# Kernel tuning notes

Hardware: AMD Instinct MI355X
Metric: run time of the kernel (lower is better)

## Reference

```python
"""Hybrid parallel-head-group trunk for a latent diffusion / flow-matching generator.

Each layer: macaron half-step SwiGLU -> parallel token mixers -> macaron half-step SwiGLU,
every sub-layer sandwich-normed (RMSNorm before and after) and adaLN-modulated
(shift / scale / gate from SiLU(c) for latent tokens, SiLU(c_ctx) for context tokens).
The token-mixing sub-layer uses ONE combined input projection whose columns are split
into four head groups: bidirectional RG-LRU, multi-head latent attention, differential
attention and windowed GQA with sink logits; group outputs are concatenated into ONE
output projection. Context tokens form an un-noised prefix processed by the same weights;
context reads only context, latent tokens read context + latent.

Inputs:  x (BATCH, SEQ, D_MODEL), c (BATCH, D_MODEL), ctx (BATCH, CTX_LEN, D_MODEL),
         c_ctx (D_MODEL,), per-layer parameters stacked over a leading DEPTH axis.
Output:  latent stream (BATCH, SEQ, D_MODEL).
"""
import math
import jax, jax.numpy as jnp
from jax import lax

D_MODEL = 2048
BATCH = 4
SEQ = 2048
DEPTH = 4

GRID_W = 64
CTX_LEN = 256
HEAD_DIM = 64
D_MIX = D_MODEL
N_GROUPS = 4
GROUP_W = D_MIX // N_GROUPS
LRU_HEADS = GROUP_W // HEAD_DIM
LRU_BLOCK = GROUP_W // LRU_HEADS
LRU_CONV = 4
LRU_C = 8.0
MLA_HEADS = 8
MLA_NOPE = 64
MLA_ROPE = 32
MLA_V = GROUP_W // MLA_HEADS
MLA_Q_RANK = 384
MLA_KV_RANK = 256
DIFF_HEADS = 4
DIFF_D = 64
DIFF_V = GROUP_W // DIFF_HEADS
GQA_Q_HEADS = GROUP_W // HEAD_DIM
GQA_KV_HEADS = 2
GQA_GROUP = GQA_Q_HEADS // GQA_KV_HEADS
WINDOW = 128
D_FF = 5632
MACARON_WEIGHT = 0.5
ROPE_BASE = 10000.0
Q_BLOCK = 128
RMS_EPS = 1e-6
NEG_INF = -1e30
N_MOD = 9

COLS_LRU = 2 * GROUP_W
COLS_MLA = MLA_Q_RANK + MLA_KV_RANK + MLA_ROPE
COLS_DIFF = 2 * DIFF_HEADS * 2 * DIFF_D + DIFF_HEADS * DIFF_V
COLS_GQA = (GQA_Q_HEADS + 2 * GQA_KV_HEADS) * HEAD_DIM
N_IN = COLS_LRU + COLS_MLA + COLS_DIFF + COLS_GQA
IN_SPLITS = (COLS_LRU, COLS_LRU + COLS_MLA, COLS_LRU + COLS_MLA + COLS_DIFF)


F32 = jnp.float32


def rmsnorm(x, g):
    xf = x.astype(F32)
    y = xf * lax.rsqrt(jnp.mean(xf * xf, axis=-1, keepdims=True) + RMS_EPS)
    return (y * g.astype(F32)).astype(x.dtype)


def axial_rope_tables(rows, rot_dim):
    row = jnp.repeat(jnp.arange(rows, dtype=F32), GRID_W)
    col = jnp.tile(jnp.arange(GRID_W, dtype=F32), rows)
    per_axis = rot_dim // 2
    inv = ROPE_BASE ** (-jnp.arange(0, per_axis, 2, dtype=F32) / per_axis)
    ang = jnp.concatenate([row[:, None] * inv, col[:, None] * inv], axis=-1)
    return jnp.cos(ang), jnp.sin(ang)


def apply_rope(x, cos, sin):
    half = x.shape[-1] // 2
    xf = x.astype(F32)
    x1, x2 = xf[..., :half], xf[..., half:]
    c = cos[None, :, None, :]
    s = sin[None, :, None, :]
    return jnp.concatenate([x1 * c - x2 * s, x1 * s + x2 * c], axis=-1).astype(x.dtype)


def modulation(cvec, w_mod, b_mod):
    m = jax.nn.silu(cvec) @ w_mod + b_mod
    return jnp.split(m, N_MOD, axis=-1)


def sublayer_in(x, g_pre, shift, scale):
    return rmsnorm(x, g_pre) * (1 + scale) + shift


def sublayer_out(x, y, g_post, gate, weight):
    return x + weight * gate * rmsnorm(y, g_post)


def swiglu(h, w_in, w_out):
    g, u = jnp.split(h @ w_in, 2, axis=-1)
    return (jax.nn.silu(g) * u) @ w_out


def ffn_sublayer(x, mods, g_pre, g_post, w_in, w_out):
    shift, scale, gate = mods
    h = sublayer_in(x, g_pre, shift, scale)
    return sublayer_out(x, swiglu(h, w_in, w_out), g_post, gate, MACARON_WEIGHT)


def merge_heads(y):
    return y.reshape(y.shape[:2] + (GROUP_W,))


def blockwise(fn, q):
    bsz, n = q.shape[:2]
    nb = n // Q_BLOCK
    qb = jnp.moveaxis(q.reshape((bsz, nb, Q_BLOCK) + q.shape[2:]), 1, 0)
    out = jnp.moveaxis(lax.map(fn, qb), 0, 1)
    return out.reshape((bsz, n) + out.shape[3:])


def softmax_attend(q, k, v, scale):
    s = jnp.einsum('bqhd,bkhd->bhqk', q, k).astype(F32) * scale
    p = jax.nn.softmax(s, axis=-1).astype(v.dtype)
    return jnp.einsum('bhqk,bkhe->bqhe', p, v)


def diff_attend(q, k, v, lam, scale):
    s = jnp.einsum('bqhjd,bkhjd->bhjqk', q, k).astype(F32) * scale
    p = jax.nn.softmax(s, axis=-1)
    w = (p[:, :, 0] - lam * p[:, :, 1]).astype(v.dtype)
    return jnp.einsum('bhqk,bkhe->bqhe', w, v)


def sink_softmax(s, sink):
    col = jnp.broadcast_to(sink, s.shape[:-1] + (1,))
    return jax.nn.softmax(jnp.concatenate([col, s], axis=-1), axis=-1)[..., 1:]


def depthwise_conv_centred(u, w, b):
    y = lax.conv_general_dilated(
        u, w[:, None, :].astype(u.dtype), window_strides=(1,),
        padding=[(LRU_CONV // 2, LRU_CONV - 1 - LRU_CONV // 2)],
        dimension_numbers=('NWC', 'WIO', 'NWC'), feature_group_count=u.shape[-1])
    return y + b.astype(u.dtype)


def rglru_coeffs(u, w_g, b_g, lam):
    bsz, n, ch = u.shape
    ub = u.reshape(bsz, n, LRU_HEADS, LRU_BLOCK)
    g = jnp.einsum('bnhi,ghij->gbnhj', ub, w_g.astype(F32)).reshape(2, bsz, n, ch)
    g = g + b_g.astype(F32)[:, None, None, :]
    r = jax.nn.sigmoid(g[0])
    i = jax.nn.sigmoid(g[1])
    log_a = -LRU_C * r * jax.nn.softplus(-lam.astype(F32))
    a = jnp.exp(log_a)
    return a, jnp.sqrt(-jnp.expm1(2.0 * log_a)) * (i * u)


def linear_scan(a, b, reverse):
    def combine(p, q):
        return p[0] * q[0], q[0] * p[1] + q[1]
    return lax.associative_scan(combine, (a, b), reverse=reverse, axis=1)[1]


def rglru_mixer(cols_lat, cols_ctx, conv_w, conv_b, w_gates, b_gates, lam, ctx_out):
    xb_l, gate_l = jnp.split(cols_lat, 2, axis=-1)
    xb_c, gate_c = jnp.split(cols_ctx, 2, axis=-1)
    u_l = depthwise_conv_centred(xb_l, conv_w, conv_b).astype(F32)
    u_c = depthwise_conv_centred(xb_c, conv_w, conv_b).astype(F32)
    h_lat, h_ctx = [], []
    for d, rev in enumerate((False, True)):
        a_c, b_c = rglru_coeffs(u_c, w_gates[d], b_gates[d], lam[d])
        hc = linear_scan(a_c, b_c, rev)
        h0 = hc[:, 0] if rev else hc[:, -1]
        a_l, b_l = rglru_coeffs(u_l, w_gates[d], b_gates[d], lam[d])
        first = -1 if rev else 0
        b_l = b_l.at[:, first].add(a_l[:, first] * h0)
        h_lat.append(linear_scan(a_l, b_l, rev))
        h_ctx.append(hc)
    y_lat = ((h_lat[0] + h_lat[1]) * jax.nn.gelu(gate_l.astype(F32))).astype(cols_lat.dtype)
    y_ctx = None
    if ctx_out:
        y_ctx = ((h_ctx[0] + h_ctx[1]) * jax.nn.gelu(gate_c.astype(F32))).astype(cols_ctx.dtype)
    return y_lat, y_ctx


def mla_queries(cols, q_norm, w_qb, rope):
    bsz, n, _ = cols.shape
    q = (rmsnorm(cols[..., :MLA_Q_RANK], q_norm) @ w_qb).reshape(bsz, n, MLA_HEADS, MLA_NOPE + MLA_ROPE)
    if rope is None:
        return q
    return jnp.concatenate([q[..., :MLA_NOPE], apply_rope(q[..., MLA_NOPE:], *rope)], axis=-1)


def mla_keys_values(cols, kv_norm, w_kvb, rope):
    bsz, n, _ = cols.shape
    ckv = cols[..., MLA_Q_RANK:MLA_Q_RANK + MLA_KV_RANK]
    k_rope = cols[..., MLA_Q_RANK + MLA_KV_RANK:][:, :, None, :]
    if rope is not None:
        k_rope = apply_rope(k_rope, *rope)
    kv = (rmsnorm(ckv, kv_norm) @ w_kvb).reshape(bsz, n, MLA_HEADS, MLA_NOPE + MLA_V)
    k = jnp.concatenate([kv[..., :MLA_NOPE],
                         jnp.broadcast_to(k_rope, (bsz, n, MLA_HEADS, MLA_ROPE))], axis=-1)
    return k, kv[..., MLA_NOPE:]


def mla_mixer(cols_lat, cols_ctx, q_norm, w_qb, kv_norm, w_kvb, rope, ctx_out):
    scale = (MLA_NOPE + MLA_ROPE) ** -0.5
    k_c, v_c = mla_keys_values(cols_ctx, kv_norm, w_kvb, None)
    k_l, v_l = mla_keys_values(cols_lat, kv_norm, w_kvb, rope)
    k_all = jnp.concatenate([k_c, k_l], axis=1)
    v_all = jnp.concatenate([v_c, v_l], axis=1)
    q_l = mla_queries(cols_lat, q_norm, w_qb, rope)
    y_lat = merge_heads(blockwise(lambda qi: softmax_attend(qi, k_all, v_all, scale), q_l))
    y_ctx = None
    if ctx_out:
        q_c = mla_queries(cols_ctx, q_norm, w_qb, None)
        y_ctx = merge_heads(softmax_attend(q_c, k_c, v_c, scale))
    return y_lat, y_ctx


def diff_project(cols, rope):
    bsz, n, _ = cols.shape
    qk = DIFF_HEADS * 2 * DIFF_D
    q = cols[..., :qk].reshape(bsz, n, 2 * DIFF_HEADS, DIFF_D)
    k = cols[..., qk:2 * qk].reshape(bsz, n, 2 * DIFF_HEADS, DIFF_D)
    v = cols[..., 2 * qk:].reshape(bsz, n, DIFF_HEADS, DIFF_V)
    if rope is not None:
        q = apply_rope(q, *rope)
        k = apply_rope(k, *rope)
    shape5 = (bsz, n, DIFF_HEADS, 2, DIFF_D)
    return q.reshape(shape5), k.reshape(shape5), v


def diff_mixer(cols_lat, cols_ctx, lam_vecs, norm_g, lam_init, rope, ctx_out):
    lv = lam_vecs.astype(F32)
    lam = jnp.exp(jnp.sum(lv[0] * lv[1])) - jnp.exp(jnp.sum(lv[2] * lv[3])) + lam_init
    scale = DIFF_D ** -0.5
    q_l, k_l, v_l = diff_project(cols_lat, rope)
    q_c, k_c, v_c = diff_project(cols_ctx, None)
    k_all = jnp.concatenate([k_c, k_l], axis=1)
    v_all = jnp.concatenate([v_c, v_l], axis=1)

    def finish(o):
        return merge_heads(rmsnorm(o, norm_g) * (1.0 - lam_init))

    y_lat = finish(blockwise(lambda qi: diff_attend(qi, k_all, v_all, lam, scale), q_l))
    y_ctx = finish(diff_attend(q_c, k_c, v_c, lam, scale)) if ctx_out else None
    return y_lat, y_ctx


def gqa_project(cols, rope):
    bsz, n, _ = cols.shape
    nq = GQA_Q_HEADS * HEAD_DIM
    nk = GQA_KV_HEADS * HEAD_DIM
    q = cols[..., :nq].reshape(bsz, n, GQA_Q_HEADS, HEAD_DIM)
    k = cols[..., nq:nq + nk].reshape(bsz, n, GQA_KV_HEADS, HEAD_DIM)
    v = cols[..., nq + nk:].reshape(bsz, n, GQA_KV_HEADS, HEAD_DIM)
    if rope is not None:
        q = apply_rope(q, *rope)
        k = apply_rope(k, *rope)
    return q.reshape(bsz, n, GQA_KV_HEADS, GQA_GROUP, HEAD_DIM), k, v


def gqa_window_attend(q, k, v, kc, vc, sink, scale):
    bsz, n, hk, grp, d = q.shape
    nb = n // WINDOW
    qb = q.reshape(bsz, nb, WINDOW, hk, grp, d)

    def band(t):
        tp = jnp.pad(t, ((0, 0), (WINDOW, WINDOW), (0, 0), (0, 0)))
        tp = tp.reshape(bsz, nb + 2, WINDOW, hk, t.shape[-1])
        return jnp.concatenate([tp[:, :-2], tp[:, 1:-1], tp[:, 2:]], axis=2)

    kb, vb = band(k), band(v)
    s_loc = jnp.einsum('bnqhgd,bnkhd->bnhgqk', qb, kb).astype(F32) * scale
    qpos = jnp.arange(nb)[:, None] * WINDOW + jnp.arange(WINDOW)[None, :]
    kpos = (jnp.arange(nb)[:, None] - 1) * WINDOW + jnp.arange(3 * WINDOW)[None, :]
    rel = kpos[:, None, :] - qpos[:, :, None]
    valid = (jnp.abs(rel) <= WINDOW) & (kpos[:, None, :] >= 0) & (kpos[:, None, :] < n)
    s_loc = jnp.where(valid[None, :, None, None], s_loc, NEG_INF)
    s_ctx = jnp.einsum('bnqhgd,bkhd->bnhgqk', qb, kc).astype(F32) * scale
    m = kc.shape[1]
    p = sink_softmax(jnp.concatenate([s_ctx, s_loc], axis=-1), sink)
    p_ctx = p[..., :m].astype(v.dtype)
    p_loc = p[..., m:].astype(v.dtype)
    o = (jnp.einsum('bnhgqk,bkhd->bnqhgd', p_ctx, vc)
         + jnp.einsum('bnhgqk,bnkhd->bnqhgd', p_loc, vb))
    return o.reshape(bsz, n, GROUP_W)


def gqa_mixer(cols_lat, cols_ctx, sink_logits, rope, ctx_out):
    scale = HEAD_DIM ** -0.5
    sink = sink_logits.astype(F32).reshape(GQA_KV_HEADS, GQA_GROUP)[:, :, None, None]
    q_l, k_l, v_l = gqa_project(cols_lat, rope)
    q_c, k_c, v_c = gqa_project(cols_ctx, None)
    y_lat = gqa_window_attend(q_l, k_l, v_l, k_c, v_c, sink, scale)
    y_ctx = None
    if ctx_out:
        s = jnp.einsum('bqhgd,bkhd->bhgqk', q_c, k_c).astype(F32) * scale
        p = sink_softmax(s, sink).astype(v_c.dtype)
        o = jnp.einsum('bhgqk,bkhd->bqhgd', p, v_c)
        y_ctx = o.reshape(o.shape[0], o.shape[1], GROUP_W)
    return y_lat, y_ctx


def parallel_mixers(h_lat, h_ctx, w_in, w_out, lru_conv_w, lru_conv_b, lru_w_gates, lru_b_gates,
                    lru_lambda, mla_q_norm, mla_w_qb, mla_kv_norm, mla_w_kvb, diff_lambda, diff_norm,
                    diff_lambda_init, gqa_sink, rope_hd, rope_mla, ctx_out):
    a_l, b_l, c_l, d_l = jnp.split(h_lat @ w_in, list(IN_SPLITS), axis=-1)
    a_c, b_c, c_c, d_c = jnp.split(h_ctx @ w_in, list(IN_SPLITS), axis=-1)
    ya = rglru_mixer(a_l, a_c, lru_conv_w, lru_conv_b, lru_w_gates, lru_b_gates, lru_lambda, ctx_out)
    yb = mla_mixer(b_l, b_c, mla_q_norm, mla_w_qb, mla_kv_norm, mla_w_kvb, rope_mla, ctx_out)
    yc = diff_mixer(c_l, c_c, diff_lambda, diff_norm, diff_lambda_init, rope_hd, ctx_out)
    yd = gqa_mixer(d_l, d_c, gqa_sink, rope_hd, ctx_out)
    y_lat = jnp.concatenate([ya[0], yb[0], yc[0], yd[0]], axis=-1) @ w_out
    y_ctx = None
    if ctx_out:
        y_ctx = jnp.concatenate([ya[1], yb[1], yc[1], yd[1]], axis=-1) @ w_out
    return y_lat, y_ctx


def setup_inputs(seed: int = 0) -> dict:
    key = jax.random.key(seed)
    ks = jax.random.split(key, 24)
    L, D = DEPTH, D_MODEL

    def nrm(k, shape, fan_in, gain=1.0):
        return jax.random.normal(k, shape, F32) * (gain * fan_in ** -0.5)

    def gain(k, shape):
        return 1.0 + 0.05 * jax.random.normal(k, shape, F32)

    u = jax.random.uniform(ks[14], (L, 2, GROUP_W), F32, 0.9, 0.999)
    s = u ** (1.0 / LRU_C)
    lru_lambda = jnp.log(s) - jnp.log1p(-s)
    return {
        "x": jax.random.normal(ks[0], (BATCH, SEQ, D), F32),
        "c": jax.random.normal(ks[1], (BATCH, D), F32),
        "ctx": jax.random.normal(ks[2], (BATCH, CTX_LEN, D), F32),
        "c_ctx": jax.random.normal(ks[3], (D,), F32),
        "w_mod": nrm(ks[4], (L, D, N_MOD * D), D, 0.5),
        "b_mod": 0.02 * jax.random.normal(ks[5], (L, N_MOD * D), F32),
        "norm_g": gain(ks[6], (L, 6, D)),
        "ffn_w_in": nrm(ks[7], (L, 2, D, 2 * D_FF), D),
        "ffn_w_out": nrm(ks[8], (L, 2, D_FF, D), D_FF),
        "w_in": nrm(ks[9], (L, D, N_IN), D),
        "w_out": nrm(ks[10], (L, D_MIX, D), D_MIX),
        "lru_conv_w": nrm(ks[11], (L, LRU_CONV, GROUP_W), LRU_CONV),
        "lru_conv_b": 0.02 * jax.random.normal(ks[12], (L, GROUP_W), F32),
        "lru_w_gates": nrm(ks[13], (L, 2, 2, LRU_HEADS, LRU_BLOCK, LRU_BLOCK), LRU_BLOCK),
        "lru_b_gates": 0.02 * jax.random.normal(ks[15], (L, 2, 2, GROUP_W), F32),
        "lru_lambda": lru_lambda,
        "mla_q_norm": gain(ks[16], (L, MLA_Q_RANK)),
        "mla_w_qb": nrm(ks[17], (L, MLA_Q_RANK, MLA_HEADS * (MLA_NOPE + MLA_ROPE)), MLA_Q_RANK),
        "mla_kv_norm": gain(ks[18], (L, MLA_KV_RANK)),
        "mla_w_kvb": nrm(ks[19], (L, MLA_KV_RANK, MLA_HEADS * (MLA_NOPE + MLA_V)), MLA_KV_RANK),
        "diff_lambda": 0.1 * jax.random.normal(ks[20], (L, 4, DIFF_D), F32),
        "diff_norm": gain(ks[21], (L, DIFF_V)),
        "gqa_sink": 0.5 * jax.random.normal(ks[22], (L, GQA_Q_HEADS), F32),
    }


def reference(x, c, ctx, c_ctx, w_mod, b_mod, norm_g, ffn_w_in, ffn_w_out, w_in, w_out,
              lru_conv_w, lru_conv_b, lru_w_gates, lru_b_gates, lru_lambda,
              mla_q_norm, mla_w_qb, mla_kv_norm, mla_w_kvb, diff_lambda, diff_norm, gqa_sink):
    n = x.shape[1]
    rows = n // GRID_W
    rope_hd = axial_rope_tables(rows, HEAD_DIM)
    rope_mla = axial_rope_tables(rows, MLA_ROPE)
    x_lat, x_ctx = x, ctx
    for layer in range(DEPTH):
        last = layer == DEPTH - 1
        mod_l = modulation(c[:, None, :], w_mod[layer], b_mod[layer])
        mod_c = modulation(c_ctx[None, None, :], w_mod[layer], b_mod[layer])
        g = norm_g[layer]
        lam_init = 0.8 - 0.6 * math.exp(-0.3 * layer)
        x_lat = ffn_sublayer(x_lat, mod_l[0:3], g[0], g[1], ffn_w_in[layer, 0], ffn_w_out[layer, 0])
        x_ctx = ffn_sublayer(x_ctx, mod_c[0:3], g[0], g[1], ffn_w_in[layer, 0], ffn_w_out[layer, 0])
        h_lat = sublayer_in(x_lat, g[2], mod_l[3], mod_l[4])
        h_ctx = sublayer_in(x_ctx, g[2], mod_c[3], mod_c[4])
        y_lat, y_ctx = parallel_mixers(
            h_lat, h_ctx, w_in[layer], w_out[layer], lru_conv_w[layer], lru_conv_b[layer],
            lru_w_gates[layer], lru_b_gates[layer], lru_lambda[layer], mla_q_norm[layer],
            mla_w_qb[layer], mla_kv_norm[layer], mla_w_kvb[layer], diff_lambda[layer],
            diff_norm[layer], lam_init, gqa_sink[layer], rope_hd, rope_mla, not last)
        x_lat = sublayer_out(x_lat, y_lat, g[3], mod_l[5], 1.0)
        if not last:
            x_ctx = sublayer_out(x_ctx, y_ctx, g[3], mod_c[5], 1.0)
            x_ctx = ffn_sublayer(x_ctx, mod_c[6:9], g[4], g[5], ffn_w_in[layer, 1], ffn_w_out[layer, 1])
        x_lat = ffn_sublayer(x_lat, mod_l[6:9], g[4], g[5], ffn_w_in[layer, 1], ffn_w_out[layer, 1])
    return x_lat
```

## Files before the change

kernel.hip:

```cpp
#include <hip/hip_runtime.h>
#include <cstdio>
#include <cstdint>
__device__ __forceinline__ int opq_s(int x) { asm volatile("" : "+s"(x)); return x; }
__device__ __forceinline__ unsigned char* opq_p(unsigned char* x) { asm volatile("" : "+s"(x)); return x; }
__device__ __forceinline__ int tid_opaque() { int t = (int)threadIdx.x; asm volatile("" : "+v"(t)); return t; }
namespace pg8 {
#define PG8_LAS __attribute__((address_space(3)))
typedef unsigned short bf16_t;
typedef short bf16x8 __attribute__((ext_vector_type(8)));
typedef float f32x4 __attribute__((ext_vector_type(4)));
typedef unsigned u32x4 __attribute__((ext_vector_type(4)));
constexpr int BM = 256, BK = 64, HALF = 128, HTB = HALF * BK * 2  , STAGE_BYTES = 8 * HTB, NXCD = 8, WGM = 8;

__host__ __device__ __forceinline__ int lds_byte(int r, int c) { const int st = (r >> 4) * 2 + (c >> 5), rr = r & 15, cc = c & 31, ob = rr * 64 + cc * 2; return st * 1024 + (ob ^ (((ob >> 9) & 1) << 5)); }
__host__ __device__ __forceinline__ void stage_rc(int b, int& R, int& C) { const int st = b / 1024, sb = b % 1024, swz = sb ^ (((sb >> 9) & 1) << 5); R = (st >> 1) * 16 + swz / 64; C = (st & 1) * 32 + (swz % 64) / 2; }
__host__ __device__ __forceinline__ int perm32(int rho) { const int n = rho >> 4, i = rho & 15; return 8 * (i >> 2) + 4 * n + (i & 3); }

struct Unit { int pm, pn; };
struct Gemm { const bf16_t* A; const bf16_t* Bt; int M, N, K, ld; };

struct StaticOrder {
    int nM, nN, nwg, G, c;
    __host__ __device__ void init(int M, int N, int G_, int c_) { nM = M / BM; nN = N / BM; nwg = nM * nN; G = G_; c = c_; }
    __host__ __device__ bool next(int i, Unit& u) const {
        const long L = (long)i * G + c; if (L >= nwg) return false;
        int wgid = (int)L; { const int q = nwg / NXCD, r = nwg % NXCD, xcd = wgid % NXCD, off = wgid / NXCD; wgid = (xcd < r ? xcd * (q + 1) : r * (q + 1) + (xcd - r) * q) + off; }
        const int nig = WGM * nN, gid = wgid / nig, fm = gid * WGM, gsz = (nM - fm) < WGM ? (nM - fm) : WGM;
        u.pm = fm + ((wgid % nig) % gsz); u.pn = (wgid % nig) / gsz; return true;
    }
    __device__ __forceinline__ void a_ready(const Unit&) const {}
    __device__ __forceinline__ void done(const Unit&) const {}
};

__device__ __forceinline__ unsigned cvt_pk_bf16(float lo, float hi) { unsigned r; asm volatile("v_cvt_pk_bf16_f32 %0, %1, %2" : "=v"(r) : "v"(lo), "v"(hi)); return r; }
typedef float f32x2 __attribute__((ext_vector_type(2)));
}
namespace pg8 {
template <class Epi, class Sched, bool ALIGN_EPI = false, bool SP2 = false>
__device__ __forceinline__ void gemm_phase(PG8_LAS unsigned char* lds, const Gemm g, const Sched& S, const Epi& E) {
    const int tid = tid_opaque(), wid = __builtin_amdgcn_readfirstlane(tid >> 6), lane = tid & 63, wr = wid >> 2, wc = wid & 3, fr = lane & 15, fq = lane >> 4;
    const int K = g.ld, nt = g.K / BK;
    unsigned voffA[2], voffB[2];
#pragma unroll
    for (int i = 0; i < 2; ++i) { int R, C; stage_rc(tid * 16 + i * 8192, R, C); const int Rb = Epi::PERM ? ((R & ~31) + perm32(R & 31)) : R;
        voffA[i] = (unsigned)(R * K + C) * 2u; voffB[i] = (unsigned)(Rb * K + C) * 2u; }
    const size_t kstep = (size_t)(BK * 2);
    const size_t hstep = (size_t)HALF * K * 2;
    const size_t tstep = 2 * hstep;
    const unsigned ldsw = (unsigned)wid * 1024u;
    const int aoff = lds_byte(wr * 64 + fr, fq * 8), boff = lds_byte(wc * 32 + fr, fq * 8);
#define PG8_SA(b, h) (((b) * 2 + (h)) * HTB)
#define PG8_SB(b, h) ((4 + (b) * 2 + (h)) * HTB)
#define PG8_STAGE(bufoff, gbase, voff) do { _Pragma("unroll") for (int _i = 0; _i < 2; ++_i) \
        __builtin_amdgcn_global_load_lds((const unsigned*)((const char*)(gbase) + (voff)[_i]), (PG8_LAS unsigned*)(lds + (bufoff) + ldsw + _i * 8192), 16, 0, 0); } while (0)
#define PG8_LDA(dst, b, h) do { _Pragma("unroll") for (int m = 0; m < 4; ++m) _Pragma("unroll") for (int k = 0; k < 2; ++k) dst[m][k] = *(const PG8_LAS bf16x8*)(lds + PG8_SA(b, h) + aoff + m * 2048 + k * 1024); } while (0)
#define PG8_LDB(dst, b, h) do { _Pragma("unroll") for (int n = 0; n < 2; ++n) _Pragma("unroll") for (int k = 0; k < 2; ++k) dst[n][k] = *(const PG8_LAS bf16x8*)(lds + PG8_SB(b, h) + boff + n * 2048 + k * 1024); } while (0)
#define PG8_MMA(ai, bj, At, Bt) do { __builtin_amdgcn_s_setprio(1); _Pragma("unroll") for (int m = 0; m < 4; ++m) _Pragma("unroll") for (int n = 0; n < 2; ++n) _Pragma("unroll") for (int k = 0; k < 2; ++k) \
        acc[ai][bj][m][n] = __builtin_amdgcn_mfma_f32_16x16x32_bf16(Bt[n][k], At[m][k], acc[ai][bj][m][n], 0, 0, 0); __builtin_amdgcn_s_setprio(0); } while (0)
#define PG8_WAIT_V(n) asm volatile("s_waitcnt vmcnt(" #n ")" ::: "memory")
#define PG8_WAIT_L(n) asm volatile("s_waitcnt lgkmcnt(" #n ")" ::: "memory")
#define PG8_BAR __builtin_amdgcn_s_barrier()
#define PG8_SCHED __builtin_amdgcn_sched_barrier(0)
    Unit cur, nxt; int ui = 0;
    if (!S.next(0, cur)) return;
    f32x4 acc[2][2][4][2];
#pragma unroll
    for (int a = 0; a < 2; ++a)
#pragma unroll
        for (int b = 0; b < 2; ++b)
#pragma unroll
            for (int m = 0; m < 4; ++m)
#pragma unroll
                for (int n = 0; n < 2; ++n) acc[a][b][m][n] = (f32x4){0.f, 0.f, 0.f, 0.f};
    bf16x8 At[4][2], B0[2][2], B1[2][2];
    const char* cA = (const char*)g.A + (size_t)cur.pm * tstep; const char* cB = (const char*)g.Bt + (size_t)cur.pn * tstep;
    S.a_ready(cur);
    if constexpr (SP2) {
        PG8_STAGE(PG8_SB(0, 0), cB, voffB); PG8_STAGE(PG8_SB(0, 1), cB + hstep, voffB); PG8_STAGE(PG8_SA(0, 0), cA, voffA); PG8_STAGE(PG8_SA(0, 1), cA + hstep, voffA);
        if (wr == 1) PG8_BAR;
        PG8_WAIT_V(2); PG8_BAR;
        PG8_STAGE(PG8_SB(1, 0), cB + kstep, voffB); PG8_STAGE(PG8_SA(1, 0), cA + kstep, voffA); PG8_STAGE(PG8_SB(1, 1), cB + hstep + kstep, voffB);
        PG8_WAIT_V(6); PG8_BAR;
    } else {
        PG8_STAGE(PG8_SB(0, 0), cB, voffB); PG8_STAGE(PG8_SA(0, 0), cA, voffA); PG8_STAGE(PG8_SB(0, 1), cB + hstep, voffB); PG8_STAGE(PG8_SA(0, 1), cA + hstep, voffA);
        if (wr == 1) PG8_BAR;
        PG8_WAIT_V(4); PG8_BAR;
        PG8_STAGE(PG8_SB(1, 0), cB + kstep, voffB); PG8_STAGE(PG8_SA(1, 0), cA + kstep, voffA); PG8_STAGE(PG8_SB(1, 1), cB + hstep + kstep, voffB);
        PG8_WAIT_V(6); PG8_BAR;
    }
    for (;;) {
        const bool has_next = S.next(ui + 1, nxt);
        const char* nA = has_next ? (const char*)g.A + (size_t)nxt.pm * tstep : cA; const char* nB = has_next ? (const char*)g.Bt + (size_t)nxt.pn * tstep : cB;
        for (int t = 0; t < nt; t += 2) {
            const bool last = (t == nt - 2);
            const char* a1 = cA + (size_t)(t + 1) * kstep;
            const char* a2 = last ? nA : cA + (size_t)(t + 2) * kstep; const char* b2 = last ? nB : cB + (size_t)(t + 2) * kstep;
            const char* a3 = a2 + kstep; const char* b3 = b2 + kstep;
            if (last && has_next) S.a_ready(nxt);
            if constexpr (SP2) {
            PG8_LDB(B0, 0, 0); PG8_LDB(B1, 0, 1); PG8_SCHED; PG8_LDA(At, 0, 0); PG8_STAGE(PG8_SA(1, 1), a1 + hstep, voffA);
            PG8_WAIT_V(8); PG8_WAIT_L(0); PG8_BAR; PG8_MMA(0, 0, At, B0); PG8_MMA(0, 1, At, B1); PG8_BAR; PG8_SCHED;
            PG8_LDA(At, 0, 1); PG8_STAGE(PG8_SB(0, 0), b2, voffB); PG8_STAGE(PG8_SB(0, 1), b2 + hstep, voffB); PG8_STAGE(PG8_SA(0, 0), a2, voffA);
            PG8_WAIT_V(8); PG8_WAIT_L(0); PG8_BAR; PG8_MMA(1, 0, At, B0); PG8_MMA(1, 1, At, B1); PG8_BAR; PG8_SCHED;
            PG8_LDB(B0, 1, 0); PG8_LDB(B1, 1, 1); PG8_SCHED; PG8_LDA(At, 1, 0); PG8_STAGE(PG8_SA(0, 1), a2 + hstep, voffA);
            PG8_WAIT_V(8); PG8_WAIT_L(0); PG8_BAR; PG8_MMA(0, 0, At, B0); PG8_MMA(0, 1, At, B1); PG8_BAR; PG8_SCHED;
            PG8_LDA(At, 1, 1); PG8_STAGE(PG8_SB(1, 0), b3, voffB); PG8_STAGE(PG8_SB(1, 1), b3 + hstep, voffB); PG8_STAGE(PG8_SA(1, 0), a3, voffA);
            PG8_WAIT_V(8); PG8_WAIT_L(0); PG8_BAR; PG8_MMA(1, 0, At, B0); PG8_MMA(1, 1, At, B1); PG8_BAR; PG8_SCHED;
            } else {
            PG8_LDB(B0, 0, 0); PG8_SCHED; PG8_LDA(At, 0, 0); PG8_STAGE(PG8_SA(1, 1), a1 + hstep, voffA);
            PG8_WAIT_L(8); PG8_BAR; PG8_WAIT_L(0); PG8_MMA(0, 0, At, B0); PG8_BAR; PG8_SCHED;
            PG8_LDB(B1, 0, 1); PG8_STAGE(PG8_SB(0, 0), b2, voffB);
            PG8_BAR; PG8_WAIT_L(0); PG8_MMA(0, 1, At, B1); PG8_BAR;
            PG8_LDA(At, 0, 1); PG8_STAGE(PG8_SA(0, 0), a2, voffA);
            PG8_BAR; PG8_WAIT_L(0); PG8_MMA(1, 0, At, B0); PG8_BAR; PG8_SCHED;
            PG8_STAGE(PG8_SB(0, 1), b2 + hstep, voffB);
            PG8_WAIT_V(6); PG8_BAR; PG8_MMA(1, 1, At, B1); PG8_BAR;
            PG8_LDB(B0, 1, 0); PG8_SCHED; PG8_LDA(At, 1, 0); PG8_STAGE(PG8_SA(0, 1), a2 + hstep, voffA);
            PG8_WAIT_L(8); PG8_BAR; PG8_WAIT_L(0); PG8_MMA(0, 0, At, B0); PG8_BAR; PG8_SCHED;
            PG8_LDB(B1, 1, 1); PG8_STAGE(PG8_SB(1, 0), b3, voffB);
            PG8_BAR; PG8_WAIT_L(0); PG8_MMA(0, 1, At, B1); PG8_BAR;
            PG8_LDA(At, 1, 1); PG8_STAGE(PG8_SA(1, 0), a3, voffA);
            PG8_BAR; PG8_WAIT_L(0); PG8_MMA(1, 0, At, B0); PG8_BAR; PG8_SCHED;
            PG8_STAGE(PG8_SB(1, 1), b3 + hstep, voffB);
            PG8_WAIT_V(6); PG8_BAR; PG8_MMA(1, 1, At, B1); PG8_BAR;
            }
        }
        if constexpr (ALIGN_EPI) { if (wr == 0) PG8_BAR; }
        if constexpr (!Epi::AFTER_DRAIN) { E(acc, cur, wr, wc, fr, fq); S.done(cur); }
        if (!has_next) break;
#pragma unroll
        for (int a = 0; a < 2; ++a)
#pragma unroll
            for (int b = 0; b < 2; ++b)
#pragma unroll
                for (int m = 0; m < 4; ++m)
#pragma unroll
                    for (int n = 0; n < 2; ++n) acc[a][b][m][n] = (f32x4){0.f, 0.f, 0.f, 0.f};
        cur = nxt; cA = nA; cB = nB; ++ui;
        if constexpr (ALIGN_EPI) { if (wr == 1) PG8_BAR; }
    }
    PG8_WAIT_V(0);
    if constexpr (!ALIGN_EPI) { if (wr == 0) PG8_BAR; }
    PG8_BAR;
    if constexpr (Epi::AFTER_DRAIN) { E.fused(acc, cur, wr, wc, fr, fq, lds, wid, lane); S.done(cur); }
#undef PG8_SA
#undef PG8_SB
#undef PG8_STAGE
#undef PG8_LDA
#undef PG8_LDB
#undef PG8_MMA
#undef PG8_WAIT_V
#undef PG8_WAIT_L
#undef PG8_BAR
#undef PG8_SCHED
}
}

#define GAS __attribute__((address_space(1)))
#define LAS __attribute__((address_space(3)))
typedef unsigned short bf16;
typedef unsigned v4u __attribute__((ext_vector_type(4)));
typedef unsigned v2u __attribute__((ext_vector_type(2)));
typedef float f32x4 __attribute__((ext_vector_type(4)));
typedef float f32x2 __attribute__((ext_vector_type(2)));

constexpr int D = 2048, NB = 4, SEQ = 2048, CTX = 256, PB = 2304, M = NB * PB, DEPTH = 4, DFF = 5632, NIN = 4000, NINP = 4096, NMODC = 9 * D;
constexpr int NT = 512, NW = 8;
constexpr int C_XB = 0, C_GATE = 512, C_MQ = 1024, C_MKV = 1408, C_MKR = 1664, C_DQ = 1696, C_DK = 2208, C_DV = 2720, C_GQ = 3232, C_GK = 3744, C_GV = 3872;

constexpr size_t MiB = 1u << 20;
constexpr size_t WS_CTL = 0;
constexpr size_t WS_MOD = 1 * MiB;
constexpr size_t WS_ROPE = 3 * MiB;
constexpr size_t WS_WFFI = 4 * MiB;
constexpr size_t WS_WFFO = WS_WFFI + 352 * MiB;
constexpr size_t WS_WIN = WS_WFFO + 176 * MiB;
constexpr size_t WS_WOUT = WS_WIN + 64 * MiB;
constexpr size_t WS_WQB = WS_WOUT + 32 * MiB;
constexpr size_t WS_WKVB = WS_WQB + 3 * MiB;
constexpr size_t WS_WG = WS_WKVB + 2 * MiB;
constexpr size_t WS_X = WS_WG + 8 * MiB;
constexpr size_t WS_H = WS_X + 72 * MiB;
constexpr size_t WS_ACT = WS_H + 36 * MiB;
constexpr size_t WS_Y = WS_ACT + 99 * MiB;
constexpr size_t WS_COLS = WS_Y + 72 * MiB;
constexpr size_t WS_U = WS_COLS + 72 * MiB;
constexpr size_t WS_GATES = WS_U + 9 * MiB;
constexpr size_t WS_QN = WS_GATES + 72 * MiB;
constexpr size_t WS_KVN = WS_QN + 7 * MiB;
constexpr size_t WS_QUP = WS_KVN + 5 * MiB;
constexpr size_t WS_KVUP = WS_QUP + 14 * MiB;
constexpr size_t WS_QM = WS_KVUP + 18 * MiB;
constexpr size_t WS_KM = WS_QM + 14 * MiB;
constexpr size_t WS_KMN = WS_KM;
constexpr size_t WS_AB = WS_KM + 14 * MiB;
constexpr size_t WS_HS = WS_AB + 72 * MiB;
constexpr size_t WS_DIFFO = WS_HS + 36 * MiB;
constexpr size_t WS_YMIX = WS_DIFFO + 36 * MiB;
constexpr size_t WS_VTD = WS_YMIX + 36 * MiB;
constexpr size_t WS_VTG = WS_VTD + 9 * MiB;
constexpr size_t WS_VTM = WS_VTG + 3 * MiB;
constexpr size_t WS_SUM = WS_VTM + 9 * MiB;
constexpr size_t WS_YP = WS_SUM + 2 * MiB;
constexpr size_t WS_END = WS_YP + 64 * MiB;

constexpr int LDS_BYTES = 147456;

struct P { const float* in[23]; float* out; unsigned char* ws; };
typedef const __attribute__((address_space(4))) P* KP;
__device__ __forceinline__ P load_P(KP kp) {
#if defined(__HIP_DEVICE_COMPILE__)
    asm volatile("" : "+s"(kp)); P r; for (int i = 0; i < 23; ++i) r.in[i] = kp->in[i]; r.out = kp->out; r.ws = kp->ws; return r;
#else
    (void)kp; return P{};
#endif
}

#define LDS_WAIT() asm volatile("s_waitcnt lgkmcnt(0)" ::: "memory")
__device__ __forceinline__ unsigned f2bf(float f) { unsigned u = __builtin_bit_cast(unsigned, f); return (u + 0x7fffu + ((u >> 16) & 1u)) >> 16; }
__device__ __forceinline__ unsigned pk2(float lo, float hi) { return f2bf(lo) | (f2bf(hi) << 16); }
__device__ __forceinline__ float bf2f(unsigned v) { return __builtin_bit_cast(float, v << 16); }
__device__ __forceinline__ float bflo(unsigned w) { return __builtin_bit_cast(float, w << 16); }
__device__ __forceinline__ float bfhi(unsigned w) { return __builtin_bit_cast(float, w & 0xffff0000u); }
template <int XM> __device__ __forceinline__ float swz_xor(float v) { return __builtin_bit_cast(float, __builtin_amdgcn_ds_swizzle(__builtin_bit_cast(int, v), (XM << 10) | 0x1f)); }
__device__ __forceinline__ void pl32swap(unsigned& a, unsigned& b) { asm volatile("s_nop 1\n\tv_permlane32_swap_b32 %0, %1\n\ts_nop 1" : "+v"(a), "+v"(b)); }
__device__ __forceinline__ float xhalf_sum(float v) { unsigned a = __builtin_bit_cast(unsigned, v), b = a; pl32swap(a, b); return __builtin_bit_cast(float, a) + __builtin_bit_cast(float, b); }
__device__ __forceinline__ float xhalf_max(float v) { unsigned a = __builtin_bit_cast(unsigned, v), b = a; pl32swap(a, b); return fmaxf(__builtin_bit_cast(float, a), __builtin_bit_cast(float, b)); }
__device__ __forceinline__ float wave_sum(float v) {
    v += swz_xor<1>(v); v += swz_xor<2>(v); v += swz_xor<4>(v); v += swz_xor<8>(v); v += swz_xor<16>(v);
    return xhalf_sum(v);
}
__device__ __forceinline__ float sigmoidf_(float x) { return 1.f / (1.f + __expf(-x)); }
__device__ __forceinline__ float siluf_(float x) { return x / (1.f + __expf(-x)); }
__device__ __forceinline__ float gelu_tanh(float x) { const float u = 0.7978845608028654f * (x + 0.044715f * x * x * x); return 0.5f * x * (1.f + tanhf(u)); }

struct TileOrder {
    pg8::StaticOrder so; int latonly;
    __device__ __forceinline__ void init(int nMt, int N, int G, int c, int lat) { so.nM = nMt; so.nN = N / 256; so.nwg = so.nM * so.nN; so.G = G; so.c = c; latonly = lat; }
    __device__ __forceinline__ bool next(int i, pg8::Unit& u) const { if (!so.next(i, u)) return false; if (latonly) u.pm = (u.pm >> 3) * 9 + 1 + (u.pm & 7); return true; }
    __device__ __forceinline__ void a_ready(const pg8::Unit&) const {}
    __device__ __forceinline__ void done(const pg8::Unit&) const {}
};
struct EpiF32 {
    static constexpr bool PERM = false, AFTER_DRAIN = false;
    float* C; int ldc;
    __device__ __forceinline__ void operator()(const f32x4 (&acc)[2][2][4][2], const pg8::Unit& u, int wr, int wc, int fr, int fq) const {
        const int row0 = u.pm * 256 + wr * 64 + fr, col0 = u.pn * 256 + wc * 32 + 4 * fq;
#pragma unroll
        for (int ai = 0; ai < 2; ++ai)
#pragma unroll
            for (int m = 0; m < 4; ++m) { float* rowp = C + (size_t)(row0 + ai * 128 + m * 16) * ldc + col0;
#pragma unroll
                for (int bj = 0; bj < 2; ++bj)
#pragma unroll
                    for (int n = 0; n < 2; ++n) *(f32x4*)(rowp + bj * 128 + n * 16) = acc[ai][bj][m][n]; }
    }
};
struct EpiB16 {
    static constexpr bool PERM = true, AFTER_DRAIN = false;
    bf16* O; int ldc;
    __device__ __forceinline__ void operator()(const f32x4 (&acc)[2][2][4][2], const pg8::Unit& u, int wr, int wc, int fr, int fq) const {
        const int row0 = u.pm * 256 + wr * 64 + fr, col0 = u.pn * 256 + wc * 32 + 8 * fq;
#pragma unroll
        for (int ai = 0; ai < 2; ++ai)
#pragma unroll
            for (int m = 0; m < 4; ++m) { bf16* rowp = O + (size_t)(row0 + ai * 128 + m * 16) * ldc + col0;
#pragma unroll
                for (int bj = 0; bj < 2; ++bj) { const f32x4 v0 = acc[ai][bj][m][0], v1 = acc[ai][bj][m][1];
                    v4u w; w.x = pg8::cvt_pk_bf16(v0[0], v0[1]); w.y = pg8::cvt_pk_bf16(v0[2], v0[3]); w.z = pg8::cvt_pk_bf16(v1[0], v1[1]); w.w = pg8::cvt_pk_bf16(v1[2], v1[3]);
                    *(v4u*)(rowp + bj * 128) = w; } }
    }
};
struct EpiSwiglu {
    static constexpr bool PERM = true, AFTER_DRAIN = false;
    bf16* O; int ldc;
    __device__ __forceinline__ void operator()(const f32x4 (&acc)[2][2][4][2], const pg8::Unit& u, int wr, int wc, int fr, int fq) const {
        const int row0 = u.pm * 256 + wr * 64 + fr, col0 = u.pn * 128 + wc * 32 + 8 * fq;
#pragma unroll
        for (int ai = 0; ai < 2; ++ai)
#pragma unroll
            for (int m = 0; m < 4; ++m) { bf16* rowp = O + (size_t)(row0 + ai * 128 + m * 16) * ldc + col0;
                float r[8];
#pragma unroll
                for (int n = 0; n < 2; ++n)
#pragma unroll
                    for (int e = 0; e < 4; ++e) { const float g = acc[ai][0][m][n][e], uu = acc[ai][1][m][n][e]; r[n * 4 + e] = siluf_(g) * uu; }
                v4u w; w.x = pg8::cvt_pk_bf16(r[0], r[1]); w.y = pg8::cvt_pk_bf16(r[2], r[3]); w.z = pg8::cvt_pk_bf16(r[4], r[5]); w.w = pg8::cvt_pk_bf16(r[6], r[7]);
                *(v4u*)rowp = w; }
    }
};

__device__ __forceinline__ void transpose_item(const float* W, int N, int K, bf16* WT, int k0, int n0, int drow0, LAS float* scr, int lane) {
#pragma unroll 8
    for (int i = 0; i < 32; ++i) { const int kk = 2 * i + (lane >> 5); scr[kk * 33 + (lane & 31)] = W[(size_t)(k0 + kk) * N + n0 + (lane & 31)]; }
    LDS_WAIT(); asm volatile("" ::: "memory");
    const int c = lane & 7;
#pragma unroll
    for (int j = 0; j < 4; ++j) { const int n = (lane >> 3) + 8 * j; const LAS float* s = scr + (8 * c) * 33 + n;
        v4u o; o.x = pk2(s[0 * 33], s[1 * 33]); o.y = pk2(s[2 * 33], s[3 * 33]); o.z = pk2(s[4 * 33], s[5 * 33]); o.w = pk2(s[6 * 33], s[7 * 33]);
        *(v4u*)(WT + (size_t)(drow0 + n) * K + k0 + 8 * c) = o; }
    LDS_WAIT(); asm volatile("" ::: "memory");
}

__device__ __forceinline__ void phase_pro1(const P& p, LAS unsigned char* lds) {
    unsigned char* wsb = opq_p(p.ws);
    const int tid = tid_opaque(), lane = tid & 63, wave = __builtin_amdgcn_readfirstlane(tid >> 6);
    const int G = gridDim.x, blk = blockIdx.x;
    {
        LAS float* sc = (LAS float*)lds;
        LAS float* red = (LAS float*)(lds + 40960);
        const float* c = p.in[1]; const float* cc = p.in[3];
        for (int i = tid; i < 5 * D; i += NT) { const int v = i / D, k = i % D; const float x = v < 4 ? c[v * D + k] : cc[k]; sc[i] = x / (1.f + expf(-x)); }
        __syncthreads();
        const float* wmod = p.in[4]; const float* bmod = p.in[5];
        float* MOD = (float*)(wsb + WS_MOD);
        for (int unit = blk; unit < DEPTH * 288; unit += G) {
            const int l = unit / 288, n0 = (unit % 288) * 64, kq = lane >> 4;
            const float* W = wmod + (size_t)l * D * NMODC + n0 + 4 * (lane & 15);
            float acc[5][4];
#pragma unroll
            for (int v = 0; v < 5; ++v)
#pragma unroll
                for (int e = 0; e < 4; ++e) acc[v][e] = 0.f;
            const int kbase = wave * 256 + kq;
#pragma unroll 4
            for (int i = 0; i < 64; ++i) { const int k = kbase + 4 * i; const f32x4 w = *(const f32x4*)(W + (size_t)k * NMODC);
#pragma unroll
                for (int v = 0; v < 5; ++v) { const float s = sc[v * D + k];
#pragma unroll
                    for (int e = 0; e < 4; ++e) acc[v][e] += s * w[e]; } }
#pragma unroll
            for (int v = 0; v < 5; ++v)
#pragma unroll
                for (int e = 0; e < 4; ++e) { float a = acc[v][e]; a += swz_xor<16>(a); a = xhalf_sum(a); acc[v][e] = a; }
            if (kq == 0) {
#pragma unroll
                for (int v = 0; v < 5; ++v)
#pragma unroll
                    for (int e = 0; e < 4; ++e) red[(wave * 5 + v) * 64 + 4 * (lane & 15) + e] = acc[v][e]; }
            __syncthreads();
            if (tid < 320) { const int v = tid / 64, col = tid % 64; float s = 0.f;
#pragma unroll
                for (int w = 0; w < 8; ++w) s += red[(w * 5 + v) * 64 + col];
                MOD[((size_t)l * 5 + v) * NMODC + n0 + col] = s + bmod[l * NMODC + n0 + col]; }
            __syncthreads();
        }
    }
    __syncthreads();
    {
        LAS float* scr = (LAS float*)(lds + wave * 16384);
        const int gw = wave * G + blk, NGW = NW * G;
        constexpr int I_FI = 32 * 352, I_FO = 88 * 64, I_IN = 32 * 125, I_OUT = 32 * 64, I_QB = 6 * 24, I_KVB = 4 * 32;
        constexpr int T_FI = 8 * I_FI, T_FO = 8 * I_FO, T_IN = 4 * I_IN, T_OUT = 4 * I_OUT, T_QB = 4 * I_QB, T_KVB = 4 * I_KVB;
        constexpr int NITEMS = T_FI + T_FO + T_IN + T_OUT + T_QB + T_KVB;
        for (int it = gw; it < NITEMS; it += NGW) {
            int r = it;
            if (r < T_FI) { const int mat = r / I_FI; r %= I_FI; const int kb = r / 352, nb = r % 352, n0 = nb * 32;
                const int half = n0 / DFF, cc = n0 % DFF, drow0 = (cc / 128) * 256 + half * 128 + (cc % 128);
                transpose_item(p.in[7] + (size_t)mat * D * (2 * DFF), 2 * DFF, D, (bf16*)(wsb + WS_WFFI) + (size_t)mat * (2 * DFF) * D, kb * 64, n0, drow0, scr, lane); continue; }
            r -= T_FI;
            if (r < T_FO) { const int mat = r / I_FO; r %= I_FO; const int kb = r / 64, nb = r % 64;
                transpose_item(p.in[8] + (size_t)mat * DFF * D, D, DFF, (bf16*)(wsb + WS_WFFO) + (size_t)mat * D * DFF, kb * 64, nb * 32, nb * 32, scr, lane); continue; }
            r -= T_FO;
            if (r < T_IN) { const int mat = r / I_IN; r %= I_IN; const int kb = r / 125, nb = r % 125;
                transpose_item(p.in[9] + (size_t)mat * D * NIN, NIN, D, (bf16*)(wsb + WS_WIN) + (size_t)mat * NINP * D, kb * 64, nb * 32, nb * 32, scr, lane); continue; }
            r -= T_IN;
            if (r < T_OUT) { const int mat = r / I_OUT; r %= I_OUT; const int kb = r / 64, nb = r % 64;
                transpose_item(p.in[10] + (size_t)mat * D * D, D, D, (bf16*)(wsb + WS_WOUT) + (size_t)mat * D * D, kb * 64, nb * 32, nb * 32, scr, lane); continue; }
            r -= T_OUT;
            if (r < T_QB) { const int mat = r / I_QB; r %= I_QB; const int kb = r / 24, nb = r % 24;
                transpose_item(p.in[17] + (size_t)mat * 384 * 768, 768, 384, (bf16*)(wsb + WS_WQB) + (size_t)mat * 768 * 384, kb * 64, nb * 32, nb * 32, scr, lane); continue; }
            r -= T_QB;
            { const int mat = r / I_KVB; r %= I_KVB; const int kb = r / 32, nb = r % 32;
                transpose_item(p.in[19] + (size_t)mat * 256 * 1024, 1024, 256, (bf16*)(wsb + WS_WKVB) + (size_t)mat * 1024 * 256, kb * 64, nb * 32, nb * 32, scr, lane); }
        }
    }
    {
        const int gt = blk * NT + tid, NGT = G * NT;
        for (int i = gt; i < DEPTH * 96 * (D / 8); i += NGT) { const int l = i / (96 * (D / 8)), r = i % (96 * (D / 8));
            *(v4u*)((bf16*)(wsb + WS_WIN) + ((size_t)l * NINP + NIN) * D + (size_t)r * 8) = (v4u){0u, 0u, 0u, 0u}; }
        const float* wg = p.in[13];
        for (int i = gt; i < DEPTH * 2048 * 64; i += NGT) { const int l = i / (2048 * 64), r = i % (2048 * 64), np = r / 64, k0 = (r % 64) * 8;
            const int c7 = np & 127, gate = (np >> 7) & 1, chunk = (np >> 8) & 3, dir = np >> 10, ch = chunk * 128 + c7, head = ch >> 6, j = ch & 63;
            v4u o = (v4u){0u, 0u, 0u, 0u};
            if ((k0 >> 6) == head) { const float* src = wg + ((((size_t)l * 2 + dir) * 2 + gate) * 8 + head) * 4096 + (size_t)(k0 & 63) * 64 + j;
                o.x = pk2(src[0], src[64]); o.y = pk2(src[128], src[192]); o.z = pk2(src[256], src[320]); o.w = pk2(src[384], src[448]); }
            *(v4u*)((bf16*)(wsb + WS_WG) + ((size_t)l * 2048 + np) * 512 + k0) = o; }
        float* rope = (float*)(wsb + WS_ROPE);
        for (int i = gt; i < SEQ * 32; i += NGT) { const int t = i / 32, k = i % 32; const float inv = powf(10000.f, -(float)(k & 15) / 16.f);
            const float ang = (k < 16 ? (float)(t / 64) : (float)(t % 64)) * inv; rope[i] = cosf(ang); rope[SEQ * 32 + i] = sinf(ang); }
        for (int i = gt; i < SEQ * 16; i += NGT) { const int t = i / 16, k = i % 16; const float inv = powf(10000.f, -(float)(k & 7) / 8.f);
            const float ang = (k < 8 ? (float)(t / 64) : (float)(t % 64)) * inv; rope[SEQ * 64 + i] = cosf(ang); rope[SEQ * 64 + SEQ * 16 + i] = sinf(ang); }
    }
}

__device__ __forceinline__ float row_rstd(const f32x4 (&v)[8]) {
    float s = 0.f;
#pragma unroll
    for (int j = 0; j < 8; ++j) s += (v[j][0] * v[j][0] + v[j][1] * v[j][1]) + (v[j][2] * v[j][2] + v[j][3] * v[j][3]);
    s = wave_sum(s);
    return 1.0f / sqrtf(s * (1.0f / D) + 1e-6f);
}
__device__ __forceinline__ void store_prenorm(bf16* hrow, int lane, const f32x4 (&v)[8], const float* g, const float* shift, const float* scale) {
    const float rstd = row_rstd(v);
#pragma unroll
    for (int j = 0; j < 8; ++j) { const int idx = lane + 64 * j;
        const f32x4 gg = ((const f32x4*)g)[idx], sh = ((const f32x4*)shift)[idx], sc = ((const f32x4*)scale)[idx];
        const f32x4 o = (v[j] * rstd) * gg * (sc + 1.0f) + sh;
        v2u w; w.x = pk2(o[0], o[1]); w.y = pk2(o[2], o[3]);
        *(v2u*)(hrow + 4 * idx) = w; }
}

__device__ __forceinline__ void phase_pro2(const P& p) {
    unsigned char* wsb = opq_p(p.ws);
    const int tid = tid_opaque(), lane = tid & 63, wave = tid >> 6, G = gridDim.x, blk = blockIdx.x;
    const int gw = wave * G + blk, NGW = NW * G;
    float* X = (float*)(wsb + WS_X); bf16* H = (bf16*)(wsb + WS_H); const float* MOD = (const float*)(wsb + WS_MOD);
    for (int row = gw; row < M; row += NGW) {
        const int b = row / PB, pp = row % PB; const bool isctx = pp < CTX; const int v = isctx ? 4 : b;
        const float* src = isctx ? p.in[2] + ((size_t)b * CTX + pp) * D : p.in[0] + ((size_t)b * SEQ + (pp - CTX)) * D;
        f32x4 xv[8];
#pragma unroll
        for (int j = 0; j < 8; ++j) xv[j] = ((const f32x4*)src)[lane + 64 * j];
#pragma unroll
        for (int j = 0; j < 8; ++j) ((f32x4*)(X + (size_t)row * D))[lane + 64 * j] = xv[j];
        const float* mod = MOD + ((size_t)0 * 5 + v) * NMODC;
        store_prenorm(H + (size_t)row * D, lane, xv, p.in[6] + (size_t)(0 * 6 + 0) * D, mod + 0 * D, mod + 1 * D);
    }
}

__device__ __forceinline__ void phase_post(const P& p, int layer, int s) {
    unsigned char* wsb = opq_p(p.ws);
    layer = opq_s(layer);
    const int tid = tid_opaque(), lane = tid & 63, wave = tid >> 6, G = gridDim.x, blk = blockIdx.x;
    const int gw = wave * G + blk, NGW = NW * G;
    float* X = (float*)(wsb + WS_X); bf16* H = (bf16*)(wsb + WS_H); const float* Y = (const float*)(wsb + WS_Y); const float* MOD = (const float*)(wsb + WS_MOD);
    const bool last = layer == DEPTH - 1, final = last && s == 2, split = !(last && s >= 1);
    const float wgt = (s == 1) ? 1.0f : 0.5f;
    const int l2 = (s < 2) ? layer : layer + 1, s2 = (s < 2) ? s + 1 : 0;
    for (int row = gw; row < M; row += NGW) {
        const int b = row / PB, pp = row % PB; const bool isctx = pp < CTX; const int v = isctx ? 4 : b;
        if (last && s >= 1 && isctx) continue;
        f32x4 yv[8], xv[8];
        if (split && row >= 8192) { const float* yp = (const float*)(wsb + WS_YP) + (size_t)(row - 8192) * D;
#pragma unroll
            for (int j = 0; j < 8; ++j) { f32x4 a = ((const f32x4*)yp)[lane + 64 * j];
#pragma unroll
                for (int sl = 1; sl < 8; ++sl) a += ((const f32x4*)(yp + (size_t)sl * 1024 * 2048))[lane + 64 * j];
                yv[j] = a; } }
        else {
#pragma unroll
            for (int j = 0; j < 8; ++j) yv[j] = ((const f32x4*)(Y + (size_t)row * D))[lane + 64 * j]; }
#pragma unroll
        for (int j = 0; j < 8; ++j) xv[j] = ((const f32x4*)(X + (size_t)row * D))[lane + 64 * j];
        const float rstd = row_rstd(yv);
        const float* gate = MOD + ((size_t)layer * 5 + v) * NMODC + (size_t)(3 * s + 2) * D;
        const float* gpost = p.in[6] + (size_t)(layer * 6 + 2 * s + 1) * D;
        float* dst = final ? p.out + ((size_t)b * SEQ + (pp - CTX)) * D : X + (size_t)row * D;
#pragma unroll
        for (int j = 0; j < 8; ++j) { const int idx = lane + 64 * j; const f32x4 ga = ((const f32x4*)gate)[idx], gp = ((const f32x4*)gpost)[idx];
            xv[j] = xv[j] + (ga * wgt) * ((yv[j] * rstd) * gp);
            ((f32x4*)dst)[idx] = xv[j]; }
        if (!final) { const float* mod = MOD + ((size_t)l2 * 5 + v) * NMODC;
            store_prenorm(H + (size_t)row * D, lane, xv, p.in[6] + (size_t)(l2 * 6 + 2 * s2) * D, mod + (size_t)(3 * s2) * D, mod + (size_t)(3 * s2 + 1) * D); }
    }
}

template <class Epi>
__device__ __forceinline__ void run_gemm(LAS unsigned char* lds, const bf16* A, const bf16* Bt, int nMt, int N, int K, int latonly, int coff, const Epi& E) {
    pg8::Gemm g{A, Bt, M, N, K, K};
    TileOrder S; S.init(nMt, N, (int)gridDim.x, (int)((blockIdx.x + coff) % gridDim.x), latonly);
    pg8::gemm_phase<Epi, TileOrder, true, true>(lds, g, S, E);
}
struct OneUnit { int pm, pn;
    __device__ __forceinline__ bool next(int i, pg8::Unit& u) const { if (i != 0) return false; u.pm = pm; u.pn = pn; return true; }
    __device__ __forceinline__ void a_ready(const pg8::Unit&) const {}
    __device__ __forceinline__ void done(const pg8::Unit&) const {}
};
__device__ __forceinline__ void run_gemm_n2048_split(LAS unsigned char* lds, const bf16* A, const bf16* Bt, int K, float* Y, float* YP) {
    { EpiF32 E{Y, D}; run_gemm(lds, A, Bt, 32, D, K, 0, 0, E); }
    __syncthreads();
    const int nkt = K / 64;
    for (int L = blockIdx.x; L < 256; L += gridDim.x) {
        const int s = L & 7, tile = L >> 3, pm = 32 + (tile >> 3), pn = tile & 7;
        const int per = nkt >> 3, odd = per & 1;
        const int kt0 = per * s + (odd ? (s & 1) : 0), nk = odd ? per + 1 - 2 * (s & 1) : per;
        pg8::Gemm g{A + (size_t)kt0 * 64, Bt + (size_t)kt0 * 64, M, D, nk * 64, K};
        OneUnit S{pm, pn};
        EpiF32 E{YP + (ptrdiff_t)s * (1024 * 2048) - (ptrdiff_t)(32 * 256) * 2048, D};
        pg8::gemm_phase<EpiF32, OneUnit, true, true>(lds, g, S, E);
        __syncthreads();
    }
}
__device__ __forceinline__ void phase_ffn_in(const P& p, LAS unsigned char* lds, int layer, int which) {
    unsigned char* wsb = opq_p(p.ws);
    layer = opq_s(layer);
    const bool lat = (layer == DEPTH - 1) && which == 1;
    EpiSwiglu E{(bf16*)(wsb + WS_ACT), DFF};
    run_gemm(lds, (const bf16*)(wsb + WS_H), (const bf16*)(wsb + WS_WFFI) + (size_t)(layer * 2 + which) * (2 * DFF) * D, lat ? 32 : 36, 2 * DFF, D, lat, 0, E);
}
__device__ __forceinline__ void phase_ffn_out(const P& p, LAS unsigned char* lds, int layer, int which) {
    unsigned char* wsb = opq_p(p.ws);
    layer = opq_s(layer);
    const bool lat = (layer == DEPTH - 1) && which == 1;
    const bf16* A = (const bf16*)(wsb + WS_ACT); const bf16* Bt = (const bf16*)(wsb + WS_WFFO) + (size_t)(layer * 2 + which) * D * DFF;
    if (lat) { EpiF32 E{(float*)(wsb + WS_Y), D}; run_gemm(lds, A, Bt, 32, D, DFF, 1, 0, E); }
    else run_gemm_n2048_split(lds, A, Bt, DFF, (float*)(wsb + WS_Y), (float*)(wsb + WS_YP));
}
__device__ __forceinline__ void phase_inproj(const P& p, LAS unsigned char* lds, int layer) {
    unsigned char* wsb = opq_p(p.ws);
    layer = opq_s(layer);
    EpiB16 E{(bf16*)(wsb + WS_COLS), NINP};
    run_gemm(lds, (const bf16*)(wsb + WS_H), (const bf16*)(wsb + WS_WIN) + (size_t)layer * NINP * D, 36, NINP, D, 0, 0, E);
}
__device__ __forceinline__ void phase_outproj(const P& p, LAS unsigned char* lds, int layer) {
    unsigned char* wsb = opq_p(p.ws);
    layer = opq_s(layer);
    const bool lat = (layer == DEPTH - 1);
    const bf16* A = (const bf16*)(wsb + WS_YMIX); const bf16* Bt = (const bf16*)(wsb + WS_WOUT) + (size_t)layer * D * D;
    if (lat) { EpiF32 E{(float*)(wsb + WS_Y), D}; run_gemm(lds, A, Bt, 32, D, D, 1, 0, E); }
    else run_gemm_n2048_split(lds, A, Bt, D, (float*)(wsb + WS_Y), (float*)(wsb + WS_YP));
}

__device__ __forceinline__ int lane_fresh() { unsigned ones = ~0u; asm volatile("" : "+s"(ones)); return (int)__builtin_amdgcn_mbcnt_hi(ones, __builtin_amdgcn_mbcnt_lo(ones, 0u)); }
struct EpiLru {
    static constexpr bool PERM = false, AFTER_DRAIN = false;
    f32x2* AB; const bf16* U; const float* bg; const float* lam;
    __device__ __forceinline__ void operator()(const f32x4 (&acc)[2][2][4][2], const pg8::Unit& u, int wr, int wc, int fr, int fq) const {
        { const int ln = lane_fresh(); fr = ln & 15; fq = ln >> 4; }
        const int dir = u.pn >> 2, ch0 = (u.pn & 3) * 128 + wc * 32 + 4 * fq, row0 = u.pm * 256 + wr * 64 + fr;
        float br[2][4], bi[2][4], sp8[2][4];
#pragma unroll
        for (int n = 0; n < 2; ++n)
#pragma unroll
            for (int e = 0; e < 4; ++e) { const int ch = ch0 + 16 * n + e; br[n][e] = bg[(dir * 2 + 0) * 512 + ch]; bi[n][e] = bg[(dir * 2 + 1) * 512 + ch]; const float ee = __expf(-lam[dir * 512 + ch]); sp8[n][e] = 8.0f * (ee < 0.03f ? ee * (1.0f - ee * (0.5f - ee * 0.33333333f)) : __logf(1.0f + ee)); }
#pragma unroll
        for (int ai = 0; ai < 2; ++ai)
#pragma unroll
            for (int m = 0; m < 4; ++m) { const size_t row = (size_t)(row0 + ai * 128 + m * 16);
#pragma unroll
                for (int n = 0; n < 2; ++n) { const v2u uw = *(const v2u*)(U + row * 512 + ch0 + 16 * n);
                    const float uu[4] = {bflo(uw.x), bfhi(uw.x), bflo(uw.y), bfhi(uw.y)};
                    float o[8];
#pragma unroll
                    for (int e = 0; e < 4; ++e) { const float gr = acc[ai][0][m][n][e] + br[n][e], gi = acc[ai][1][m][n][e] + bi[n][e];
                        const float r = __builtin_amdgcn_rcpf(1.f + __expf(-gr)), ig = __builtin_amdgcn_rcpf(1.f + __expf(-gi));
                        const float log_a = -r * sp8[n][e], x2 = 2.0f * log_a;
                        const float om = x2 > -0.1f ? -x2 * (1.0f + x2 * (0.5f + x2 * (0.16666667f + x2 * 0.041666667f))) : 1.0f - __expf(x2);
                        o[2 * e] = __expf(log_a); o[2 * e + 1] = __builtin_amdgcn_sqrtf(om) * (ig * uu[e]); }
                    f32x4* dst = (f32x4*)(AB + ((size_t)dir * M + row) * 512 + ch0 + 16 * n);
                    dst[0] = (f32x4){o[0], o[1], o[2], o[3]}; dst[1] = (f32x4){o[4], o[5], o[6], o[7]}; } }
    }
};
struct EpiKvup {
    static constexpr bool PERM = true, AFTER_DRAIN = false;
    bf16* KMN; bf16* VTM;
    __device__ __forceinline__ void operator()(const f32x4 (&acc)[2][2][4][2], const pg8::Unit& u, int wr, int wc, int fr, int fq) const {
        { const int ln = lane_fresh(); fr = ln & 15; fq = ln >> 4; }
        const int row0 = u.pm * 256 + wr * 64 + fr, b = u.pm / 9, p0 = (u.pm % 9) * 256 + wr * 64 + fr;
#pragma unroll
        for (int ai = 0; ai < 2; ++ai)
#pragma unroll
            for (int m = 0; m < 4; ++m) { const size_t row = (size_t)(row0 + ai * 128 + m * 16); const int pp = p0 + ai * 128 + m * 16;
#pragma unroll
                for (int bj = 0; bj < 2; ++bj) { const int h = 2 * u.pn + bj; const f32x4 v0 = acc[ai][bj][m][0], v1 = acc[ai][bj][m][1];
                    if (wc < 2) { v4u w; w.x = pg8::cvt_pk_bf16(v0[0], v0[1]); w.y = pg8::cvt_pk_bf16(v0[2], v0[3]); w.z = pg8::cvt_pk_bf16(v1[0], v1[1]); w.w = pg8::cvt_pk_bf16(v1[2], v1[3]);
                        *(v4u*)(KMN + row * 512 + h * 64 + wc * 32 + 8 * fq) = w; }
                    else { bf16* vt = VTM + ((size_t)b * 512 + h * 64 + (wc - 2) * 32 + 8 * fq) * PB + pp;
                        vt[0 * (size_t)PB] = (bf16)f2bf(v0[0]); vt[1 * (size_t)PB] = (bf16)f2bf(v0[1]); vt[2 * (size_t)PB] = (bf16)f2bf(v0[2]); vt[3 * (size_t)PB] = (bf16)f2bf(v0[3]);
                        vt[4 * (size_t)PB] = (bf16)f2bf(v1[0]); vt[5 * (size_t)PB] = (bf16)f2bf(v1[1]); vt[6 * (size_t)PB] = (bf16)f2bf(v1[2]); vt[7 * (size_t)PB] = (bf16)f2bf(v1[3]); } } }
    }
};
__device__ __forceinline__ void phase_mgemm(const P& p, LAS unsigned char* lds, int layer) {
    unsigned char* wsb = opq_p(p.ws);
    layer = opq_s(layer);
    { EpiB16 E{(bf16*)(wsb + WS_QUP), 768};
      run_gemm(lds, (const bf16*)(wsb + WS_QN), (const bf16*)(wsb + WS_WQB) + (size_t)layer * 768 * 384, 36, 768, 384, 0, 0, E); }
    __syncthreads();
    { EpiKvup E{(bf16*)(wsb + WS_KMN), (bf16*)(wsb + WS_VTM)};
      run_gemm(lds, (const bf16*)(wsb + WS_KVN), (const bf16*)(wsb + WS_WKVB) + (size_t)layer * 1024 * 256, 36, 1024, 256, 0, 148, E); }
    __syncthreads();
    { EpiLru E{(f32x2*)(wsb + WS_AB), (const bf16*)(wsb + WS_U), p.in[14] + (size_t)layer * 2 * 2 * 512, p.in[15] + (size_t)layer * 2 * 512};
      run_gemm(lds, (const bf16*)(wsb + WS_U), (const bf16*)(wsb + WS_WG) + (size_t)layer * 2048 * 512, 36, 2048, 512, 0, 0, E); }
}


__device__ __forceinline__ void transpose_tok_item(const bf16* src, int ss, bf16* dst, LAS unsigned short* scr, int lane) {
#pragma unroll
    for (int i = 0; i < 8; ++i) { const int id = lane + 64 * i, row = id >> 3, ch = id & 7;
        const v4u w = *(const v4u*)(src + (size_t)row * ss + ch * 8);
        LAS unsigned* d = (LAS unsigned*)(scr + row * 66 + ch * 8);
        d[0] = w.x; d[1] = w.y; d[2] = w.z; d[3] = w.w; }
    LDS_WAIT(); asm volatile("" ::: "memory");
#pragma unroll
    for (int i = 0; i < 8; ++i) { const int id = lane + 64 * i, e = id >> 3, ch = id & 7;
        unsigned v[8];
#pragma unroll
        for (int k = 0; k < 8; ++k) v[k] = scr[(ch * 8 + k) * 66 + e];
        v4u w; w.x = v[0] | (v[1] << 16); w.y = v[2] | (v[3] << 16); w.z = v[4] | (v[5] << 16); w.w = v[6] | (v[7] << 16);
        *(v4u*)(dst + (size_t)e * PB + ch * 8) = w; }
    LDS_WAIT(); asm volatile("" ::: "memory");
}
__device__ __forceinline__ void phase_prep(const P& p, LAS unsigned char* lds, int layer) {
    unsigned char* wsb = opq_p(p.ws);
    layer = opq_s(layer);
    const int tid = tid_opaque(), lane = tid & 63, wave = tid >> 6, G = gridDim.x, blk = blockIdx.x;
    const int gw = wave * G + blk, NGW = NW * G;
    bf16* COLS = (bf16*)(wsb + WS_COLS); bf16* U = (bf16*)(wsb + WS_U); bf16* QN = (bf16*)(wsb + WS_QN); bf16* KVN = (bf16*)(wsb + WS_KVN);
    const float* rope = (const float*)(wsb + WS_ROPE);
    const float* cw = p.in[11] + (size_t)layer * 4 * 512; const float* cb = p.in[12] + (size_t)layer * 512;
    const float* qg = p.in[16] + (size_t)layer * 384; const float* kvg = p.in[18] + (size_t)layer * 256;
    auto unpack8 = [](const v4u& w, float (&f)[8]) { f[0] = bflo(w.x); f[1] = bfhi(w.x); f[2] = bflo(w.y); f[3] = bfhi(w.y); f[4] = bflo(w.z); f[5] = bfhi(w.z); f[6] = bflo(w.w); f[7] = bfhi(w.w); };
    auto pack8 = [](const float (&f)[8]) { v4u w; w.x = pk2(f[0], f[1]); w.y = pk2(f[2], f[3]); w.z = pk2(f[4], f[5]); w.w = pk2(f[6], f[7]); return w; };
    for (int row = gw; row < M; row += NGW) {
        const int pp = row % PB; const bool isctx = pp < CTX;
        const int lo = isctx ? 0 : CTX, hi = isctx ? CTX : PB;
        bf16* crow = COLS + (size_t)row * NINP;
        { float acc[8];
          { const f32x4 b0 = *(const f32x4*)(cb + 8 * lane), b1 = *(const f32x4*)(cb + 8 * lane + 4);
            acc[0] = b0[0]; acc[1] = b0[1]; acc[2] = b0[2]; acc[3] = b0[3]; acc[4] = b1[0]; acc[5] = b1[1]; acc[6] = b1[2]; acc[7] = b1[3]; }
#pragma unroll
          for (int j = 0; j < 4; ++j) { const int q = pp + j - 2;
              if (q >= lo && q < hi) { float xv[8]; unpack8(*(const v4u*)(crow + (ptrdiff_t)(j - 2) * NINP + C_XB + 8 * lane), xv);
                  const f32x4 w0 = *(const f32x4*)(cw + j * 512 + 8 * lane), w1 = *(const f32x4*)(cw + j * 512 + 8 * lane + 4);
#pragma unroll
                  for (int e = 0; e < 4; ++e) { acc[e] += w0[e] * xv[e]; acc[4 + e] += w1[e] * xv[4 + e]; } } }
          *(v4u*)(U + (size_t)row * 512 + 8 * lane) = pack8(acc); }
        { float v[8]; float s = 0.f; const int l8 = lane < 48 ? lane : 47;
          unpack8(*(const v4u*)(crow + C_MQ + 8 * l8), v);
          if (lane < 48) {
#pragma unroll
              for (int e = 0; e < 8; ++e) s += v[e] * v[e]; }
          s = wave_sum(s); const float rstd = 1.0f / sqrtf(s * (1.0f / 384.f) + 1e-6f);
          const f32x4 g0 = *(const f32x4*)(qg + 8 * l8), g1 = *(const f32x4*)(qg + 8 * l8 + 4);
#pragma unroll
          for (int e = 0; e < 4; ++e) { v[e] = v[e] * rstd * g0[e]; v[4 + e] = v[4 + e] * rstd * g1[e]; }
          if (lane < 48) *(v4u*)(QN + (size_t)row * 384 + 8 * lane) = pack8(v); }
        { float v[8]; float s = 0.f; const int l8 = lane & 31;
          unpack8(*(const v4u*)(crow + C_MKV + 8 * l8), v);
          if (lane < 32) {
#pragma unroll
              for (int e = 0; e < 8; ++e) s += v[e] * v[e]; }
          s = wave_sum(s); const float rstd = 1.0f / sqrtf(s * (1.0f / 256.f) + 1e-6f);
          const f32x4 g0 = *(const f32x4*)(kvg + 8 * l8), g1 = *(const f32x4*)(kvg + 8 * l8 + 4);
#pragma unroll
          for (int e = 0; e < 4; ++e) { v[e] = v[e] * rstd * g0[e]; v[4 + e] = v[4 + e] * rstd * g1[e]; }
          if (lane < 32) *(v4u*)(KVN + (size_t)row * 256 + 8 * lane) = pack8(v); }
        if (!isctx) { const int t = pp - CTX; const int c = lane & 3, hsub = lane >> 2;
            const float* ct = rope + (size_t)t * 32 + 8 * c; const float* st = ct + SEQ * 32;
            const f32x4 c0 = *(const f32x4*)ct, c1 = *(const f32x4*)(ct + 4), s0 = *(const f32x4*)st, s1 = *(const f32x4*)(st + 4);
            const float cs[8] = {c0[0], c0[1], c0[2], c0[3], c1[0], c1[1], c1[2], c1[3]}, sn[8] = {s0[0], s0[1], s0[2], s0[3], s1[0], s1[1], s1[2], s1[3]};
#pragma unroll
            for (int k = 0; k < 2; ++k) { const int hd = 16 * k + hsub;
                if (hd < 26) { bf16* hp = crow + (hd < 16 ? C_DQ + hd * 64 : C_GQ + (hd - 16) * 64) + 8 * c;
                    float a[8], b[8], o1[8], o2[8]; unpack8(*(const v4u*)hp, a); unpack8(*(const v4u*)(hp + 32), b);
#pragma unroll
                    for (int e = 0; e < 8; ++e) { o1[e] = a[e] * cs[e] - b[e] * sn[e]; o2[e] = a[e] * sn[e] + b[e] * cs[e]; }
                    *(v4u*)hp = pack8(o1); *(v4u*)(hp + 32) = pack8(o2); } }
            if (lane < 2) { const float* ct2 = rope + SEQ * 64 + (size_t)t * 16 + 8 * lane; const float* st2 = ct2 + SEQ * 16;
                const f32x4 d0 = *(const f32x4*)ct2, d1 = *(const f32x4*)(ct2 + 4), e0 = *(const f32x4*)st2, e1 = *(const f32x4*)(st2 + 4);
                const float cs2[8] = {d0[0], d0[1], d0[2], d0[3], d1[0], d1[1], d1[2], d1[3]}, sn2[8] = {e0[0], e0[1], e0[2], e0[3], e1[0], e1[1], e1[2], e1[3]};
                bf16* hp = crow + C_MKR + 8 * lane;
                float a[8], b[8], o1[8], o2[8]; unpack8(*(const v4u*)hp, a); unpack8(*(const v4u*)(hp + 16), b);
#pragma unroll
                for (int e = 0; e < 8; ++e) { o1[e] = a[e] * cs2[e] - b[e] * sn2[e]; o2[e] = a[e] * sn2[e] + b[e] * cs2[e]; }
                *(v4u*)hp = pack8(o1); *(v4u*)(hp + 16) = pack8(o2); }
        }
    }
    { LAS unsigned short* scr = (LAS unsigned short*)(lds + wave * 16384);
      bf16* VTD = (bf16*)(wsb + WS_VTD); bf16* VTG = (bf16*)(wsb + WS_VTG);
      for (int it = gw; it < NB * 36 * 10; it += NGW) { const int b = it / 360, r = it % 360, tb = r / 10, cb = r % 10;
          const bf16* s = COLS + ((size_t)b * PB + tb * 64) * NINP + (cb < 8 ? C_DV + cb * 64 : C_GV + (cb - 8) * 64);
          bf16* d = cb < 8 ? VTD + ((size_t)b * 512 + cb * 64) * PB + tb * 64 : VTG + ((size_t)b * 128 + (cb - 8) * 64) * PB + tb * 64;
          transpose_tok_item(s, NINP, d, scr, lane); } }
}

__device__ __forceinline__ void phase_prep2(const P& p, LAS unsigned char* lds, int layer) {
    unsigned char* wsb = opq_p(p.ws);
    layer = opq_s(layer);
    const int tid = tid_opaque(), lane = tid & 63, wave = tid >> 6, G = gridDim.x, blk = blockIdx.x;
    const int gw = wave * G + blk, NGW = NW * G;
    const bf16* COLS = (const bf16*)(wsb + WS_COLS); const bf16* U = (const bf16*)(wsb + WS_U);
    const bf16* QUP = (const bf16*)(wsb + WS_QUP); const bf16* KVUP = (const bf16*)(wsb + WS_KVUP);
    bf16* QM = (bf16*)(wsb + WS_QM); bf16* KM = (bf16*)(wsb + WS_KM);
    const float* GATES = (const float*)(wsb + WS_GATES); f32x2* AB = (f32x2*)(wsb + WS_AB);
    const float* rope = (const float*)(wsb + WS_ROPE);
    const float* bg = p.in[14] + (size_t)layer * 2 * 2 * 512; const float* lam = p.in[15] + (size_t)layer * 2 * 512;
    for (int row = gw; row < M; row += NGW) {
        const int pp = row % PB; const bool isctx = pp < CTX; const int t = pp - CTX;
#pragma unroll
        for (int j = 0; j < 12; ++j) { const int e = lane + 64 * j, h = e / 96, d = e % 96;
            float qv = bf2f(QUP[(size_t)row * 768 + e]);
            if (d >= 64 && !isctx) { const int i = (d - 64) & 15; const bool second = (d - 64) >= 16;
                const float c = rope[SEQ * 64 + t * 16 + i], sn = rope[SEQ * 64 + SEQ * 16 + t * 16 + i];
                const float x1 = bf2f(QUP[(size_t)row * 768 + h * 96 + 64 + i]), x2 = bf2f(QUP[(size_t)row * 768 + h * 96 + 80 + i]);
                qv = second ? (x1 * sn + x2 * c) : (x1 * c - x2 * sn); }
            QM[(size_t)row * 768 + e] = (bf16)f2bf(qv);
            KM[(size_t)row * 768 + e] = d < 64 ? KVUP[(size_t)row * 1024 + h * 128 + d] : COLS[(size_t)row * NINP + C_MKR + (d - 64)]; }
#pragma unroll
        for (int dir = 0; dir < 2; ++dir)
#pragma unroll
            for (int cblk = 0; cblk < 8; ++cblk) { const int ch = cblk * 64 + lane;
                const float* gp = GATES + (size_t)row * 2048 + ((dir * 4 + (ch >> 7)) * 2) * 128 + (ch & 127);
                const float gr = gp[0] + bg[(dir * 2 + 0) * 512 + ch], gi = gp[128] + bg[(dir * 2 + 1) * 512 + ch];
                const float r = 1.f / (1.f + expf(-gr)), ig = 1.f / (1.f + expf(-gi));
                const float sp = log1pf(expf(-lam[dir * 512 + ch]));
                const float log_a = -8.0f * r * sp, a = expf(log_a);
                const float u = bf2f(U[(size_t)row * 512 + ch]);
                const float bco = sqrtf(-expm1f(2.0f * log_a)) * (ig * u);
                AB[((size_t)dir * M + row) * 512 + ch] = (f32x2){a, bco}; }
    }
    { LAS unsigned short* scr = (LAS unsigned short*)(lds + wave * 16384);
      bf16* VTM = (bf16*)(wsb + WS_VTM);
      for (int it = gw; it < NB * 36 * 8; it += NGW) { const int b = it / 288, r = it % 288, tb = r / 8, hh = r % 8;
          transpose_tok_item(KVUP + ((size_t)b * PB + tb * 64) * 1024 + hh * 128 + 64, 1024, VTM + ((size_t)b * 512 + hh * 64) * PB + tb * 64, scr, lane); } }
}

template <int DQK, int DV, int MODE, bool OUTF32>
__device__ __forceinline__ void naive_attn(const bf16* Q, int qs, const bf16* K, int ks, const bf16* V, int vs, void* O, int os,
                                           int b, int pp0, int lane, float scale, float sink) {
    const size_t rowbase = (size_t)b * PB; const int pp = pp0 + lane;
    float q[DQK], o[DV];
    { const bf16* qr = Q + (rowbase + pp) * qs;
#pragma unroll
      for (int c = 0; c < DQK / 8; ++c) { const v4u w = *(const v4u*)(qr + 8 * c);
          q[8 * c + 0] = bflo(w.x); q[8 * c + 1] = bfhi(w.x); q[8 * c + 2] = bflo(w.y); q[8 * c + 3] = bfhi(w.y);
          q[8 * c + 4] = bflo(w.z); q[8 * c + 5] = bfhi(w.z); q[8 * c + 6] = bflo(w.w); q[8 * c + 7] = bfhi(w.w); } }
    const float sl2 = scale * 1.4426950408889634f;
#pragma unroll
    for (int d = 0; d < DQK; ++d) q[d] *= sl2;
#pragma unroll
    for (int e = 0; e < DV; ++e) o[e] = 0.f;
    float m = (MODE == 1) ? sink * 1.4426950408889634f : -1e30f, l = (MODE == 1) ? 1.f : 0.f;
    const bool isctx = pp0 < CTX; const int t = pp - CTX, t0 = pp0 - CTX;
    for (int seg = 0; seg < 2; ++seg) {
        int k0, k1;
        if (seg == 0) { k0 = 0; k1 = CTX; }
        else { if (isctx) break;
            if (MODE == 0) { k0 = CTX; k1 = PB; }
            else { const int a0 = t0 - 128 < 0 ? 0 : t0 - 128, a1 = t0 + 63 + 128 > SEQ - 1 ? SEQ - 1 : t0 + 63 + 128; k0 = CTX + a0; k1 = CTX + a1 + 1; } }
        for (int key = k0; key < k1; ++key) {
            const bf16* kr = K + (rowbase + key) * ks; const bf16* vr = V + (rowbase + key) * vs;
            asm volatile("" : "+v"(kr)); asm volatile("" : "+v"(vr));
            float s = 0.f;
#pragma unroll
            for (int c = 0; c < DQK / 8; ++c) { const v4u w = *(const v4u*)(kr + 8 * c);
                s += q[8 * c + 0] * bflo(w.x); s += q[8 * c + 1] * bfhi(w.x); s += q[8 * c + 2] * bflo(w.y); s += q[8 * c + 3] * bfhi(w.y);
                s += q[8 * c + 4] * bflo(w.z); s += q[8 * c + 5] * bfhi(w.z); s += q[8 * c + 6] * bflo(w.w); s += q[8 * c + 7] * bfhi(w.w); }
            bool valid = true;
            if (MODE == 1 && seg == 1) { const int rel = (key - CTX) - t; valid = (rel <= 128) && (rel >= -128); }
            if (valid) {
                const float mn = fmaxf(m, s), alpha = exp2f(m - mn), pr = exp2f(s - mn);
                l = l * alpha + pr; m = mn;
#pragma unroll
                for (int c = 0; c < DV / 8; ++c) { const v4u w = *(const v4u*)(vr + 8 * c);
                    o[8 * c + 0] = o[8 * c + 0] * alpha + pr * bflo(w.x); o[8 * c + 1] = o[8 * c + 1] * alpha + pr * bfhi(w.x);
                    o[8 * c + 2] = o[8 * c + 2] * alpha + pr * bflo(w.y); o[8 * c + 3] = o[8 * c + 3] * alpha + pr * bfhi(w.y);
                    o[8 * c + 4] = o[8 * c + 4] * alpha + pr * bflo(w.z); o[8 * c + 5] = o[8 * c + 5] * alpha + pr * bfhi(w.z);
                    o[8 * c + 6] = o[8 * c + 6] * alpha + pr * bflo(w.w); o[8 * c + 7] = o[8 * c + 7] * alpha + pr * bfhi(w.w); }
            }
        }
    }
    const float il = 1.f / l;
    if (OUTF32) { float* orow = (float*)O + (rowbase + pp) * os;
#pragma unroll
        for (int e = 0; e < DV; e += 4) *(f32x4*)(orow + e) = (f32x4){o[e] * il, o[e + 1] * il, o[e + 2] * il, o[e + 3] * il}; }
    else { bf16* orow = (bf16*)O + (rowbase + pp) * os;
#pragma unroll
        for (int e = 0; e < DV; e += 8) { v4u w; w.x = pk2(o[e] * il, o[e + 1] * il); w.y = pk2(o[e + 2] * il, o[e + 3] * il); w.z = pk2(o[e + 4] * il, o[e + 5] * il); w.w = pk2(o[e + 6] * il, o[e + 7] * il);
            *(v4u*)(orow + e) = w; } }
}


typedef short bf16x8 __attribute__((ext_vector_type(8)));
typedef float f32x16 __attribute__((ext_vector_type(16)));
__device__ __forceinline__ int crow16(int r, int hi) { return (r & 3) + 8 * (r >> 2) + 4 * hi; }

typedef __bf16 bf16x2_t __attribute__((ext_vector_type(2)));
__device__ __forceinline__ unsigned cvtpk_s(float lo, float hi) { const f32x2 v = {lo, hi}; const bf16x2_t b = __builtin_convertvector(v, bf16x2_t); return __builtin_bit_cast(unsigned, b); }
template <int DQK, int DV, int MODE, bool OUTF32>
__device__ __forceinline__ void attn_unit(LAS unsigned char* lds, const bf16* Qb, int qs, const bf16* Kb, int ks, const bf16* Kb2, int ks2, const float* ropeq, const bf16* VTb, void* Ob, int os,
                                          int q0, int ntd, float scale, float sink, int tid_in) {
    int tid = tid_in; asm volatile("" : "+v"(tid));
    constexpr int RSK = DQK * 2 + 16, RSV = 136, KBUF = 64 * RSK, VBUF = DV * RSV, CPR = DQK / 8, NKC = 64 * CPR, NVC = DV * 8;
    constexpr int NKI = (NKC + NT - 1) / NT, NVI = NVC / NT, ND0 = DQK / 16, NDB = DV / 32;
    const int lane = tid & 63, wave = __builtin_amdgcn_readfirstlane(tid >> 6), r32 = lane & 31, hi = lane >> 5;
    int ta = 4, ntiles = ntd;
    if (MODE == 1) { if (q0 < CTX) ntiles = 4; else { const int t0 = q0 - CTX; const int lo = t0 - 128 < 0 ? 0 : t0 - 128, hh = t0 + 383 > SEQ - 1 ? SEQ - 1 : t0 + 383; ta = 4 + (lo >> 6); ntiles = 4 + ((hh >> 6) - (lo >> 6) + 1); } }
#define TILE_OF(i) ((MODE == 1 && (i) >= 4) ? ta + (i) - 4 : (i))
    const int qrow = q0 + wave * 32 + r32;
    bf16x8 qf[ND0];
#pragma unroll
    for (int d0 = 0; d0 < ND0; ++d0) qf[d0] = *(const bf16x8*)(Qb + (size_t)qrow * qs + 16 * d0 + 8 * hi);
    if (DQK == 96 && ropeq != nullptr) {
        const float* cs = ropeq + (size_t)(qrow - CTX) * 16 + 8 * hi; const float* sn = cs + SEQ * 16;
        const f32x4 c0 = *(const f32x4*)cs, c1 = *(const f32x4*)(cs + 4), s0 = *(const f32x4*)sn, s1 = *(const f32x4*)(sn + 4);
        float y1[8], y2[8];
#pragma unroll
        for (int j = 0; j < 8; ++j) { const float x1 = bf2f((unsigned short)qf[ND0 - 2][j]), x2 = bf2f((unsigned short)qf[ND0 - 1][j]);
            const float cc = j < 4 ? c0[j] : c1[j - 4], ss = j < 4 ? s0[j] : s1[j - 4];
            y1[j] = x1 * cc - x2 * ss; y2[j] = x1 * ss + x2 * cc; }
        qf[ND0 - 2] = __builtin_bit_cast(bf16x8, (v4u){cvtpk_s(y1[0], y1[1]), cvtpk_s(y1[2], y1[3]), cvtpk_s(y1[4], y1[5]), cvtpk_s(y1[6], y1[7])});
        qf[ND0 - 1] = __builtin_bit_cast(bf16x8, (v4u){cvtpk_s(y2[0], y2[1]), cvtpk_s(y2[2], y2[3]), cvtpk_s(y2[4], y2[5]), cvtpk_s(y2[6], y2[7])});
    }
    f32x16 o[NDB];
#pragma unroll
    for (int db = 0; db < NDB; ++db)
#pragma unroll
        for (int r = 0; r < 16; ++r) o[db][r] = 0.f;
    const float c = scale * 1.4426950408889634f;
    float m = (MODE == 1) ? sink / scale : -1e30f, l = (MODE == 1 && hi == 0) ? 1.f : 0.f;
    v4u kreg[NKI], vreg[NVI];
#pragma unroll
    for (int i_ = 0; i_ < NKI; ++i_) kreg[i_] = (v4u){0u, 0u, 0u, 0u};
#pragma unroll
    for (int i_ = 0; i_ < NVI; ++i_) vreg[i_] = (v4u){0u, 0u, 0u, 0u};
#define LOAD_TILE(tile) do { const int kb_ = (tile) * 64; \
        _Pragma("unroll") for (int i_ = 0; i_ < NKI; ++i_) { const int id_ = tid + NT * i_; if (id_ < NKC) { const int row_ = id_ / CPR, ch_ = id_ % CPR; kreg[i_] = (DQK == 96 && ch_ >= 8) ? *(const v4u*)(Kb2 + (size_t)(kb_ + row_) * ks2 + (ch_ - 8) * 8) : *(const v4u*)(Kb + (size_t)(kb_ + row_) * ks + ch_ * 8); } } \
        _Pragma("unroll") for (int i_ = 0; i_ < NVI; ++i_) { const int id_ = tid + NT * i_, d_ = id_ >> 3, ch_ = id_ & 7; vreg[i_] = *(const v4u*)(VTb + (size_t)d_ * PB + kb_ + ch_ * 8); } } while (0)
#define STORE_TILE(buf) do { \
        _Pragma("unroll") for (int i_ = 0; i_ < NKI; ++i_) { const int id_ = tid + NT * i_; if (id_ < NKC) { const int row_ = id_ / CPR, ch_ = id_ % CPR; *(LAS v4u*)(lds + (buf) * KBUF + row_ * RSK + ch_ * 16) = kreg[i_]; } } \
        _Pragma("unroll") for (int i_ = 0; i_ < NVI; ++i_) { const int id_ = tid + NT * i_, d_ = id_ >> 3, ch_ = id_ & 7; LAS v2u* w_ = (LAS v2u*)(lds + 2 * KBUF + (buf) * VBUF + d_ * RSV + ch_ * 16); \
            w_[0] = (v2u){vreg[i_].x, vreg[i_].y}; w_[1] = (v2u){vreg[i_].z, vreg[i_].w}; } } while (0)
    LOAD_TILE(TILE_OF(0)); STORE_TILE(0); __syncthreads();
    for (int i = 0; i < ntiles; ++i) {
        const int cur = i & 1, tile = TILE_OF(i);
        if (i + 1 < ntiles) LOAD_TILE(TILE_OF(i + 1));
        bool active = true;
        if (MODE == 1 && i >= 4) { const int kt0 = tile * 64 - CTX, qt0 = q0 - CTX + wave * 32; active = (kt0 + 63 >= qt0 - 128) && (kt0 <= qt0 + 31 + 128); }
        if (active) {
            f32x16 p0, p1;
#pragma unroll
            for (int r = 0; r < 16; ++r) { p0[r] = 0.f; p1[r] = 0.f; }
            const LAS unsigned char* kb = lds + cur * KBUF + r32 * RSK + hi * 16;
#pragma unroll
            for (int d0 = 0; d0 < ND0; ++d0) { const bf16x8 k0 = *(const LAS bf16x8*)(kb + d0 * 32), k1 = *(const LAS bf16x8*)(kb + 32 * RSK + d0 * 32);
                p0 = __builtin_amdgcn_mfma_f32_32x32x16_bf16(k0, qf[d0], p0, 0, 0, 0); p1 = __builtin_amdgcn_mfma_f32_32x32x16_bf16(k1, qf[d0], p1, 0, 0, 0); }
            if (MODE == 1 && i >= 4) { const int rel0 = (tile * 64 - CTX) - (qrow - CTX);
#pragma unroll
                for (int r = 0; r < 16; ++r) { const int ra = rel0 + crow16(r, hi), rb = ra + 32;
                    if (ra > 128 || ra < -128) p0[r] = -1e30f; if (rb > 128 || rb < -128) p1[r] = -1e30f; } }
            float mx = fmaxf(p0[0], p1[0]);
#pragma unroll
            for (int r = 1; r < 16; ++r) mx = fmaxf(mx, fmaxf(p0[r], p1[r]));
            mx = xhalf_max(mx);
            const float mn = fmaxf(m, mx), alpha = __builtin_amdgcn_exp2f((m - mn) * c), nmc = -mn * c; m = mn;
            float sum = 0.f;
#pragma unroll
            for (int r = 0; r < 16; ++r) { p0[r] = __builtin_amdgcn_exp2f(fmaf(p0[r], c, nmc)); p1[r] = __builtin_amdgcn_exp2f(fmaf(p1[r], c, nmc)); sum += p0[r] + p1[r]; }
            l = l * alpha + sum;
            if (!__all(alpha == 1.f)) {
#pragma unroll
                for (int db = 0; db < NDB; ++db)
#pragma unroll
                    for (int r = 0; r < 16; ++r) o[db][r] *= alpha; }
            const LAS unsigned char* vb = lds + 2 * KBUF + cur * VBUF + r32 * RSV + hi * 8;
#pragma unroll
            for (int s = 0; s < 4; ++s) { const int rb = (s & 1) * 8;
                v4u pw;
                if (s < 2) { pw.x = cvtpk_s(p0[rb + 0], p0[rb + 1]); pw.y = cvtpk_s(p0[rb + 2], p0[rb + 3]); pw.z = cvtpk_s(p0[rb + 4], p0[rb + 5]); pw.w = cvtpk_s(p0[rb + 6], p0[rb + 7]); }
                else       { pw.x = cvtpk_s(p1[rb + 0], p1[rb + 1]); pw.y = cvtpk_s(p1[rb + 2], p1[rb + 3]); pw.z = cvtpk_s(p1[rb + 4], p1[rb + 5]); pw.w = cvtpk_s(p1[rb + 6], p1[rb + 7]); }
                const bf16x8 pf = __builtin_bit_cast(bf16x8, pw);
#pragma unroll
                for (int db = 0; db < NDB; ++db) { const LAS unsigned char* vp = vb + db * 32 * RSV + s * 32;
                    const v2u a0 = *(const LAS v2u*)(vp), a1 = *(const LAS v2u*)(vp + 16);
                    const bf16x8 vf = __builtin_bit_cast(bf16x8, (v4u){a0.x, a0.y, a1.x, a1.y});
                    o[db] = __builtin_amdgcn_mfma_f32_32x32x16_bf16(vf, pf, o[db], 0, 0, 0); }
                __builtin_amdgcn_sched_barrier(0); }
        }
        if (i + 1 < ntiles) STORE_TILE(cur ^ 1);
        __syncthreads();
    }
#undef LOAD_TILE
#undef STORE_TILE
#undef TILE_OF
    l = xhalf_sum(l);
    const float il = 1.f / l;
#pragma unroll
    for (int db = 0; db < NDB; ++db)
#pragma unroll
        for (int rr = 0; rr < 4; ++rr) { const int d = 32 * db + 8 * rr + 4 * hi;
            const float a = o[db][4 * rr] * il, b = o[db][4 * rr + 1] * il, cc = o[db][4 * rr + 2] * il, dd = o[db][4 * rr + 3] * il;
            if (OUTF32) *(f32x4*)((float*)Ob + (size_t)qrow * os + d) = (f32x4){a, b, cc, dd};
            else *(v2u*)((bf16*)Ob + (size_t)qrow * os + d) = (v2u){cvtpk_s(a, b), cvtpk_s(cc, dd)}; }
}

__device__ __forceinline__ void phase_att(const P& p, LAS unsigned char* lds, int layer) {
    unsigned char* wsb = opq_p(p.ws);
    layer = opq_s(layer);
    const int tid = tid_opaque(), lane = tid & 63, wave = __builtin_amdgcn_readfirstlane(tid >> 6), G = gridDim.x, blk = blockIdx.x;
    const int gw = wave * G + blk;
    const bool last = layer == DEPTH - 1;
    const bf16* COLS = (const bf16*)(wsb + WS_COLS);
    const bf16* QUP = (const bf16*)(wsb + WS_QUP); const bf16* KMN = (const bf16*)(wsb + WS_KMN);
    const bf16* VTD = (const bf16*)(wsb + WS_VTD); const bf16* VTG = (const bf16*)(wsb + WS_VTG); const bf16* VTM = (const bf16*)(wsb + WS_VTM);
    bf16* YMIX = (bf16*)(wsb + WS_YMIX); float* DIFFO = (float*)(wsb + WS_DIFFO);
    const f32x2* AB = (const f32x2*)(wsb + WS_AB);
    { f32x2* SUM = (f32x2*)(wsb + WS_SUM);
      for (int it = gw; it < NB * 2 * 36 * 8; it += NW * G) { const int g = it & 7, c = (it >> 3) % 36, dir = (it / 288) & 1, b = it / 576, ch = g * 64 + lane;
          const f32x2* ab = AB + ((size_t)dir * M + (size_t)b * PB + c * 64) * 512 + ch;
          float A = 1.f, H = 0.f;
          if (dir == 0) {
#pragma unroll 16
              for (int q = 0; q < 64; ++q) { const f32x2 cf = ab[(size_t)q * 512]; H = cf.x * H + cf.y; A *= cf.x; }
          } else {
#pragma unroll 16
              for (int q = 63; q >= 0; --q) { const f32x2 cf = ab[(size_t)q * 512]; H = cf.x * H + cf.y; A *= cf.x; }
          }
          const int ord = dir == 0 ? c : (c <= 3 ? 3 - c : 39 - c);
          SUM[(((size_t)dir * NB + b) * 40 + ord) * 512 + ch] = (f32x2){A, H}; } }
    for (int u = blk; u < 256; u += G) {
        const int xcd = u & 7, j = u >> 3, grp = xcd * 4 + (j >> 3), qb = j & 7, b = grp >> 3, hh = grp & 7, q0 = CTX + qb * 256;
        const size_t rb = (size_t)b * PB;
        attn_unit<96, 64, 0, false>(lds, QUP + rb * 768 + hh * 96, 768, KMN + rb * 512 + hh * 64, 512, COLS + rb * NINP + C_MKR, NINP, (const float*)(wsb + WS_ROPE) + SEQ * 64, VTM + ((size_t)b * 512 + hh * 64) * PB, YMIX + rb * 2048 + 512 + hh * 64, 2048, q0, 36, 0.10206207261596575f, 0.f, tid);
        for (int vh = 0; vh < 2; ++vh)
            attn_unit<64, 64, 0, true>(lds, COLS + rb * NINP + C_DQ + hh * 64, NINP, COLS + rb * NINP + C_DK + hh * 64, NINP, nullptr, 0, nullptr, VTD + ((size_t)b * 512 + (hh >> 1) * 128 + vh * 64) * PB, DIFFO + rb * 1024 + hh * 128 + vh * 64, 1024, q0, 36, 0.125f, 0.f, tid);
        attn_unit<64, 64, 1, false>(lds, COLS + rb * NINP + C_GQ + hh * 64, NINP, COLS + rb * NINP + C_GK + (hh >> 2) * 64, NINP, nullptr, 0, nullptr, VTG + ((size_t)b * 128 + (hh >> 2) * 64) * PB, YMIX + rb * 2048 + 1536 + hh * 64, 2048, q0, 0, 0.125f, p.in[22][layer * 8 + hh], tid);
    }
    if (!last) {
        for (int u = blk; u < 96; u += G) { const int kind = u >> 5, b = (u >> 3) & 3, hh = u & 7; const size_t rb = (size_t)b * PB;
            if (kind == 0) attn_unit<96, 64, 0, false>(lds, QUP + rb * 768 + hh * 96, 768, KMN + rb * 512 + hh * 64, 512, COLS + rb * NINP + C_MKR, NINP, nullptr, VTM + ((size_t)b * 512 + hh * 64) * PB, YMIX + rb * 2048 + 512 + hh * 64, 2048, 0, 4, 0.10206207261596575f, 0.f, tid);
            else if (kind == 1) { for (int vh = 0; vh < 2; ++vh) attn_unit<64, 64, 0, true>(lds, COLS + rb * NINP + C_DQ + hh * 64, NINP, COLS + rb * NINP + C_DK + hh * 64, NINP, nullptr, 0, nullptr, VTD + ((size_t)b * 512 + (hh >> 1) * 128 + vh * 64) * PB, DIFFO + rb * 1024 + hh * 128 + vh * 64, 1024, 0, 4, 0.125f, 0.f, tid); }
            else attn_unit<64, 64, 1, false>(lds, COLS + rb * NINP + C_GQ + hh * 64, NINP, COLS + rb * NINP + C_GK + (hh >> 2) * 64, NINP, nullptr, 0, nullptr, VTG + ((size_t)b * 128 + (hh >> 2) * 64) * PB, YMIX + rb * 2048 + 1536 + hh * 64, 2048, 0, 0, 0.125f, p.in[22][layer * 8 + hh], tid);
        }
    }
}

__device__ __forceinline__ void phase_mixfin(const P& p, LAS unsigned char* lds, int layer) {
    layer = opq_s(layer);
    unsigned char* wsb = opq_p(p.ws);
    const int tid = tid_opaque(), lane = tid & 63, wave = tid >> 6, G = gridDim.x, blk = blockIdx.x;
    const int gw = wave * G + blk, NGW = NW * G;
    const bool last = layer == DEPTH - 1;
    const bf16* COLS = (const bf16*)(wsb + WS_COLS); bf16* YMIX = (bf16*)(wsb + WS_YMIX); const float* DIFFO = (const float*)(wsb + WS_DIFFO);
    { const f32x2* AB = (const f32x2*)(wsb + WS_AB); const f32x2* SUM = (const f32x2*)(wsb + WS_SUM);
      LAS float* hf = (LAS float*)(lds + wave * 16384);
      for (int it = gw; it < NB * 36 * 8; it += NGW) { const int g = it & 7, c = (it >> 3) % 36, b = it / 288, ch = g * 64 + lane;
          if (last && c < 4) continue;
          { const f32x2* sm = SUM + (((size_t)0 * NB + b) * 40) * 512 + ch; float h = 0.f;
            for (int o = 0; o < c; ++o) { const f32x2 s = sm[(size_t)o * 512]; h = s.x * h + s.y; }
            const f32x2* ab = AB + ((size_t)0 * M + (size_t)b * PB + c * 64) * 512 + ch;
#pragma unroll 16
            for (int q = 0; q < 64; ++q) { const f32x2 cf = ab[(size_t)q * 512]; h = cf.x * h + cf.y; hf[q * 64 + lane] = h; } }
          { const int ord = c <= 3 ? 3 - c : 39 - c;
            const f32x2* sm = SUM + (((size_t)1 * NB + b) * 40) * 512 + ch; float h = 0.f;
            for (int o = 0; o < ord; ++o) { const f32x2 s = sm[(size_t)o * 512]; h = s.x * h + s.y; }
            const f32x2* ab = AB + ((size_t)1 * M + (size_t)b * PB + c * 64) * 512 + ch;
            LDS_WAIT();
#pragma unroll 8
            for (int q = 63; q >= 0; --q) { const f32x2 cf = ab[(size_t)q * 512]; h = cf.x * h + cf.y; const size_t row = (size_t)b * PB + c * 64 + q;
                const float gt = bf2f(COLS[row * NINP + C_GATE + ch]);
                YMIX[row * 2048 + ch] = (bf16)f2bf((hf[q * 64 + lane] + h) * gelu_tanh(gt)); } }
          LDS_WAIT(); } }
    const float* lv = p.in[20] + (size_t)layer * 4 * 64; const float* dg = p.in[21] + (size_t)layer * 128;
    const float lam_init = 0.8f - 0.6f * expf(-0.3f * (float)layer);
    const float lam = expf(wave_sum(lv[lane] * lv[64 + lane])) - expf(wave_sum(lv[128 + lane] * lv[192 + lane])) + lam_init;
    for (int row = gw; row < M; row += NGW) {
        const int pp = row % PB; if (last && pp < CTX) continue;
#pragma unroll
        for (int hh = 0; hh < 4; ++hh) { float o[2]; float s = 0.f;
#pragma unroll
            for (int j = 0; j < 2; ++j) { const int e = lane + 64 * j;
                o[j] = DIFFO[(size_t)row * 1024 + (2 * hh) * 128 + e] - lam * DIFFO[(size_t)row * 1024 + (2 * hh + 1) * 128 + e]; s += o[j] * o[j]; }
            s = wave_sum(s); const float rstd = 1.0f / sqrtf(s * (1.0f / 128.f) + 1e-6f);
#pragma unroll
            for (int j = 0; j < 2; ++j) { const int e = lane + 64 * j; YMIX[(size_t)row * 2048 + 1024 + hh * 128 + e] = (bf16)f2bf(o[j] * rstd * dg[e] * (1.0f - lam_init)); } }
    }
}

#define XB_TMO      128
#define XB_XCNT(j)  (256  + 64 * (j))
#define XB_XSUB(j)  (1280 + 64 * (j))
#define XB_XGEN(j)  (2304 + 64 * (j))
#define XB_TOP      3328
#define XB_TOPGEN   3392
#define XCD_BAR_WORDS 3456
#define XB_SPIN_CAP (1u << 18)

__device__ __forceinline__ unsigned xb_ld(unsigned* p)              { return __hip_atomic_load(p, __ATOMIC_RELAXED, __HIP_MEMORY_SCOPE_AGENT); }
__device__ __forceinline__ unsigned xb_add(unsigned* p, unsigned v) { return __hip_atomic_fetch_add(p, v, __ATOMIC_RELAXED, __HIP_MEMORY_SCOPE_AGENT); }
__device__ __forceinline__ unsigned xb_xcc_id() { return (unsigned)__builtin_amdgcn_s_getreg((3 << 11) | 20) & 0xFu; }
#define XB_SPIN(cond, bar) do { unsigned _sp = 0; while (cond) { __builtin_amdgcn_s_sleep(1); \
    if ((++_sp & 255u) == 0u) { if (xb_ld(&(bar)[XB_TMO])) break; if (_sp > XB_SPIN_CAP) { atomicAdd(&(bar)[XB_TMO], 1u); break; } } } } while (0)

struct XcdBarrier {
    unsigned* bar; unsigned x;
    volatile LAS unsigned* st;
};

__device__ __forceinline__ XcdBarrier xcd_barrier_post(unsigned* bar, volatile LAS unsigned* st) {
    XcdBarrier b; b.bar = bar; b.x = xb_xcc_id(); b.st = st;
    if (threadIdx.x == 0) (void)xb_add(&bar[XB_XCNT(b.x)], 1u);
    return b;
}
__device__ __forceinline__ void xcd_barrier_complete(unsigned* bar, unsigned x, unsigned& nloc, unsigned& nx) {
    const unsigned G = gridDim.x * gridDim.y * gridDim.z;
    unsigned sum, cnt, mine, sp = 0u;
    for (;;) {
        sum = 0u; cnt = 0u; mine = 0u;
#pragma unroll
        for (unsigned j = 0; j < 16; ++j) { const unsigned c = xb_ld(&bar[XB_XCNT(j)]); sum += c; cnt += (c > 0u) ? 1u : 0u; mine = (j == x) ? c : mine; }
        if (sum == G) break;
        __builtin_amdgcn_s_sleep(1);
        if ((++sp & 255u) == 0u) { if (xb_ld(&bar[XB_TMO])) break; if (sp > XB_SPIN_CAP) { atomicAdd(&bar[XB_TMO], 1u); break; } }
    }
    nloc = mine > 0u ? mine : 1u; nx = cnt > 0u ? cnt : 1u;
}

__device__ __forceinline__ void xcd_barrier(const XcdBarrier& b) {
    asm volatile("s_waitcnt vmcnt(0)" ::: "memory");
    __syncthreads();
    if (threadIdx.x == 0) {
        unsigned* bar = b.bar; const unsigned bx = xb_xcc_id();
        __builtin_amdgcn_s_waitcnt(0);
        unsigned nloc = b.st[0], nx = b.st[1];
        if (nloc == 0u) { xcd_barrier_complete(bar, bx, nloc, nx); b.st[0] = nloc; b.st[1] = nx; }
        const unsigned old = xb_add(&bar[XB_XSUB(bx)], 1u);
        const unsigned gen = old / nloc;
        if (old + 1u == (gen + 1u) * nloc) {
            __builtin_amdgcn_fence(__ATOMIC_RELEASE, "agent");
            asm volatile("s_waitcnt vmcnt(0)" ::: "memory");
            const unsigned og = xb_add(&bar[XB_TOP], 1u);
            const unsigned tg = og / nx;
            if (og + 1u == (tg + 1u) * nx) xb_add(&bar[XB_TOPGEN], 1u);
            else XB_SPIN(xb_ld(&bar[XB_TOPGEN]) == tg, bar);
            __builtin_amdgcn_fence(__ATOMIC_ACQUIRE, "agent");
            xb_add(&bar[XB_XGEN(bx)], 1u);
            asm volatile("s_waitcnt vmcnt(0)" ::: "memory");
        } else {
            XB_SPIN(xb_ld(&bar[XB_XGEN(bx)]) == gen, bar);
            __builtin_amdgcn_fence(__ATOMIC_ACQUIRE, "agent");
            asm volatile("s_waitcnt vmcnt(0)" ::: "memory");
        }
    }
    __syncthreads();
}

constexpr int CW_BAR = 4096;
constexpr size_t CTL_ZERO_BYTES = 1 * MiB;
constexpr int LDSCTL_OFF = 131072, MISC_OFF = LDSCTL_OFF + 320;

__global__ void __launch_bounds__(NT, 2) k_mega(P p) {
    extern __shared__ __attribute__((aligned(16))) unsigned char lds_raw[];
    LAS unsigned char* lds = (LAS unsigned char*)lds_raw;
    const KP kp = (KP)__builtin_amdgcn_kernarg_segment_ptr();
    for (int u = threadIdx.x; u < (LDS_BYTES - LDSCTL_OFF) / 4; u += NT) ((LAS unsigned*)(lds + LDSCTL_OFF))[u] = 0u;
    __syncthreads();
    unsigned* barw = (unsigned*)(p.ws + WS_CTL) + CW_BAR;
    XcdBarrier bar = xcd_barrier_post(barw, (volatile LAS unsigned*)(lds + MISC_OFF) + 8);
#define GB() xcd_barrier(bar)
    phase_pro1(load_P(kp), lds); GB();
    phase_pro2(load_P(kp)); GB();
    for (int l = 0; l < DEPTH; ++l) {
        for (int which = 0; which < 2; ++which) {
            phase_ffn_in(load_P(kp), lds, l, which); GB();
            phase_ffn_out(load_P(kp), lds, l, which); GB();
            phase_post(load_P(kp), l, which == 0 ? 0 : 2); GB();
            if (which == 0) {
                phase_inproj(load_P(kp), lds, l); GB();
                phase_prep(load_P(kp), lds, l); GB();
                phase_mgemm(load_P(kp), lds, l); GB();
                phase_att(load_P(kp), lds, l); GB();
                phase_mixfin(load_P(kp), lds, l); GB();
                phase_outproj(load_P(kp), lds, l); GB();
                phase_post(load_P(kp), l, 1); GB();
            }
        }
    }
#undef GB
    if (__hip_atomic_load(barw + XB_TMO, __ATOMIC_RELAXED, __HIP_MEMORY_SCOPE_AGENT) != 0u) {
        const float q = __builtin_nanf("");
        for (size_t i = (size_t)blockIdx.x * NT + threadIdx.x; i < (size_t)NB * SEQ * D; i += (size_t)gridDim.x * NT) p.out[i] = q;
    }
}

extern "C" void kernel_launch(void* const* d_in, const int* in_sizes, int n_in, void* d_out, int out_size, void* d_ws, size_t ws_size, hipStream_t stream) {
    static int grid = 0;
    if (grid == 0) {
        if (n_in != 23 || out_size != NB * SEQ * D || ws_size < WS_END) { fprintf(stderr, "kernel_launch: unexpected shapes (n_in %d out %d ws %zu need %zu)\n", n_in, out_size, ws_size, (size_t)WS_END); grid = -1; return; }
        int dev = 0, cus = 0, per_cu = 0;
        if (hipGetDevice(&dev) != hipSuccess || hipDeviceGetAttribute(&cus, hipDeviceAttributeMultiprocessorCount, dev) != hipSuccess) { grid = -1; return; }
        if (hipFuncSetAttribute((const void*)k_mega, hipFuncAttributeMaxDynamicSharedMemorySize, LDS_BYTES) != hipSuccess) { fprintf(stderr, "kernel_launch: hipFuncSetAttribute failed\n"); grid = -1; return; }
        if (hipOccupancyMaxActiveBlocksPerMultiprocessor(&per_cu, (const void*)k_mega, NT, LDS_BYTES) != hipSuccess || per_cu < 1)
            fprintf(stderr, "kernel_launch: note: occupancy query reports %d workgroups per CU\n", per_cu);
        (void)hipGetLastError();
        grid = cus;
    }
    if (grid < 0) return;
    if (hipMemsetAsync((char*)d_ws + WS_CTL, 0, CTL_ZERO_BYTES, stream) != hipSuccess) { fprintf(stderr, "kernel_launch: memset failed\n"); return; }
    P p{};
    for (int i = 0; i < 23; ++i) p.in[i] = (const float*)d_in[i];
    p.out = (float*)d_out; p.ws = (unsigned char*)d_ws;
    hipLaunchKernelGGL(k_mega, dim3(grid), dim3(NT), LDS_BYTES, stream, p);
}
```

Measured before the change: 8.658 ms.

## Derive thread index from wave id and mbcnt; fuse differential-attention value halves

```diff
diff --git a/kernel.hip b/kernel.hip
--- a/kernel.hip
+++ b/kernel.hip
@@ -3,7 +3,8 @@
 #include <cstdint>
 __device__ __forceinline__ int opq_s(int x) { asm volatile("" : "+s"(x)); return x; }
 __device__ __forceinline__ unsigned char* opq_p(unsigned char* x) { asm volatile("" : "+s"(x)); return x; }
-__device__ __forceinline__ int tid_opaque() { int t = (int)threadIdx.x; asm volatile("" : "+v"(t)); return t; }
+__device__ __forceinline__ int lane_fresh() { unsigned ones = ~0u; asm volatile("" : "+s"(ones)); return (int)__builtin_amdgcn_mbcnt_hi(ones, __builtin_amdgcn_mbcnt_lo(ones, 0u)); }
+__device__ __forceinline__ int tid_opaque(int wv) { unsigned ones = ~0u; asm volatile("" : "+s"(ones)); const int ln = (int)__builtin_amdgcn_mbcnt_hi(ones, __builtin_amdgcn_mbcnt_lo(ones, 0u)); return (wv << 6) | ln; }
 namespace pg8 {
 #define PG8_LAS __attribute__((address_space(3)))
 typedef unsigned short bf16_t;
@@ -17,7 +18,7 @@
 __host__ __device__ __forceinline__ int perm32(int rho) { const int n = rho >> 4, i = rho & 15; return 8 * (i >> 2) + 4 * n + (i & 3); }
 
 struct Unit { int pm, pn; };
-struct Gemm { const bf16_t* A; const bf16_t* Bt; int M, N, K, ld; };
+struct Gemm { const bf16_t* A; const bf16_t* Bt; int M, N, K, ld, wv; };
 
 struct StaticOrder {
     int nM, nN, nwg, G, c;
@@ -38,7 +39,7 @@
 namespace pg8 {
 template <class Epi, class Sched, bool ALIGN_EPI = false, bool SP2 = false>
 __device__ __forceinline__ void gemm_phase(PG8_LAS unsigned char* lds, const Gemm g, const Sched& S, const Epi& E) {
-    const int tid = tid_opaque(), wid = __builtin_amdgcn_readfirstlane(tid >> 6), lane = tid & 63, wr = wid >> 2, wc = wid & 3, fr = lane & 15, fq = lane >> 4;
+    const int tid = tid_opaque(g.wv), wid = __builtin_amdgcn_readfirstlane(tid >> 6), lane = tid & 63, wr = wid >> 2, wc = wid & 3, fr = lane & 15, fq = lane >> 4;
     const int K = g.ld, nt = g.K / BK;
     unsigned voffA[2], voffB[2];
 #pragma unroll
@@ -207,12 +208,13 @@
 constexpr int LDS_BYTES = 147456;
 
 struct P { const float* in[23]; float* out; unsigned char* ws; };
+struct PX { const float* in[23]; float* out; unsigned char* ws; int wv; };
 typedef const __attribute__((address_space(4))) P* KP;
-__device__ __forceinline__ P load_P(KP kp) {
+__device__ __forceinline__ PX load_P(KP kp, int wv) {
 #if defined(__HIP_DEVICE_COMPILE__)
-    asm volatile("" : "+s"(kp)); P r; for (int i = 0; i < 23; ++i) r.in[i] = kp->in[i]; r.out = kp->out; r.ws = kp->ws; return r;
+    asm volatile("" : "+s"(kp)); PX r; for (int i = 0; i < 23; ++i) r.in[i] = kp->in[i]; r.out = kp->out; r.ws = kp->ws; r.wv = wv; return r;
 #else
-    (void)kp; return P{};
+    (void)kp; (void)wv; return PX{};
 #endif
 }
 
@@ -302,9 +304,9 @@
     LDS_WAIT(); asm volatile("" ::: "memory");
 }
 
-__device__ __forceinline__ void phase_pro1(const P& p, LAS unsigned char* lds) {
-    unsigned char* wsb = opq_p(p.ws);
-    const int tid = tid_opaque(), lane = tid & 63, wave = __builtin_amdgcn_readfirstlane(tid >> 6);
+__device__ __forceinline__ void phase_pro1(const PX& p, LAS unsigned char* lds) {
+    unsigned char* wsb = opq_p(p.ws);
+    const int tid = tid_opaque(p.wv), lane = tid & 63, wave = __builtin_amdgcn_readfirstlane(tid >> 6);
     const int G = gridDim.x, blk = blockIdx.x;
     {
         LAS float* sc = (LAS float*)lds;
@@ -411,9 +413,9 @@
         *(v2u*)(hrow + 4 * idx) = w; }
 }
 
-__device__ __forceinline__ void phase_pro2(const P& p) {
-    unsigned char* wsb = opq_p(p.ws);
-    const int tid = tid_opaque(), lane = tid & 63, wave = tid >> 6, G = gridDim.x, blk = blockIdx.x;
+__device__ __forceinline__ void phase_pro2(const PX& p) {
+    unsigned char* wsb = opq_p(p.ws);
+    const int tid = tid_opaque(p.wv), lane = tid & 63, wave = tid >> 6, G = gridDim.x, blk = blockIdx.x;
     const int gw = wave * G + blk, NGW = NW * G;
     float* X = (float*)(wsb + WS_X); bf16* H = (bf16*)(wsb + WS_H); const float* MOD = (const float*)(wsb + WS_MOD);
     for (int row = gw; row < M; row += NGW) {
@@ -429,10 +431,10 @@
     }
 }
 
-__device__ __forceinline__ void phase_post(const P& p, int layer, int s) {
+__device__ __forceinline__ void phase_post(const PX& p, int layer, int s) {
     unsigned char* wsb = opq_p(p.ws);
     layer = opq_s(layer);
-    const int tid = tid_opaque(), lane = tid & 63, wave = tid >> 6, G = gridDim.x, blk = blockIdx.x;
+    const int tid = tid_opaque(p.wv), lane = tid & 63, wave = tid >> 6, G = gridDim.x, blk = blockIdx.x;
     const int gw = wave * G + blk, NGW = NW * G;
     float* X = (float*)(wsb + WS_X); bf16* H = (bf16*)(wsb + WS_H); const float* Y = (const float*)(wsb + WS_Y); const float* MOD = (const float*)(wsb + WS_MOD);
     const bool last = layer == DEPTH - 1, final = last && s == 2, split = !(last && s >= 1);
@@ -467,8 +469,8 @@
 }
 
 template <class Epi>
-__device__ __forceinline__ void run_gemm(LAS unsigned char* lds, const bf16* A, const bf16* Bt, int nMt, int N, int K, int latonly, int coff, const Epi& E) {
-    pg8::Gemm g{A, Bt, M, N, K, K};
+__device__ __forceinline__ void run_gemm(int wv, LAS unsigned char* lds, const bf16* A, const bf16* Bt, int nMt, int N, int K, int latonly, int coff, const Epi& E) {
+    pg8::Gemm g{A, Bt, M, N, K, K, wv};
     TileOrder S; S.init(nMt, N, (int)gridDim.x, (int)((blockIdx.x + coff) % gridDim.x), latonly);
     pg8::gemm_phase<Epi, TileOrder, true, true>(lds, g, S, E);
 }
@@ -477,52 +479,51 @@
     __device__ __forceinline__ void a_ready(const pg8::Unit&) const {}
     __device__ __forceinline__ void done(const pg8::Unit&) const {}
 };
-__device__ __forceinline__ void run_gemm_n2048_split(LAS unsigned char* lds, const bf16* A, const bf16* Bt, int K, float* Y, float* YP) {
-    { EpiF32 E{Y, D}; run_gemm(lds, A, Bt, 32, D, K, 0, 0, E); }
+__device__ __forceinline__ void run_gemm_n2048_split(int wv, LAS unsigned char* lds, const bf16* A, const bf16* Bt, int K, float* Y, float* YP) {
+    { EpiF32 E{Y, D}; run_gemm(wv, lds, A, Bt, 32, D, K, 0, 0, E); }
     __syncthreads();
     const int nkt = K / 64;
     for (int L = blockIdx.x; L < 256; L += gridDim.x) {
         const int s = L & 7, tile = L >> 3, pm = 32 + (tile >> 3), pn = tile & 7;
         const int per = nkt >> 3, odd = per & 1;
         const int kt0 = per * s + (odd ? (s & 1) : 0), nk = odd ? per + 1 - 2 * (s & 1) : per;
-        pg8::Gemm g{A + (size_t)kt0 * 64, Bt + (size_t)kt0 * 64, M, D, nk * 64, K};
+        pg8::Gemm g{A + (size_t)kt0 * 64, Bt + (size_t)kt0 * 64, M, D, nk * 64, K, wv};
         OneUnit S{pm, pn};
         EpiF32 E{YP + (ptrdiff_t)s * (1024 * 2048) - (ptrdiff_t)(32 * 256) * 2048, D};
         pg8::gemm_phase<EpiF32, OneUnit, true, true>(lds, g, S, E);
         __syncthreads();
     }
 }
-__device__ __forceinline__ void phase_ffn_in(const P& p, LAS unsigned char* lds, int layer, int which) {
+__device__ __forceinline__ void phase_ffn_in(const PX& p, LAS unsigned char* lds, int layer, int which) {
     unsigned char* wsb = opq_p(p.ws);
     layer = opq_s(layer);
     const bool lat = (layer == DEPTH - 1) && which == 1;
     EpiSwiglu E{(bf16*)(wsb + WS_ACT), DFF};
-    run_gemm(lds, (const bf16*)(wsb + WS_H), (const bf16*)(wsb + WS_WFFI) + (size_t)(layer * 2 + which) * (2 * DFF) * D, lat ? 32 : 36, 2 * DFF, D, lat, 0, E);
-}
-__device__ __forceinline__ void phase_ffn_out(const P& p, LAS unsigned char* lds, int layer, int which) {
+    run_gemm(p.wv, lds, (const bf16*)(wsb + WS_H), (const bf16*)(wsb + WS_WFFI) + (size_t)(layer * 2 + which) * (2 * DFF) * D, lat ? 32 : 36, 2 * DFF, D, lat, 0, E);
+}
+__device__ __forceinline__ void phase_ffn_out(const PX& p, LAS unsigned char* lds, int layer, int which) {
     unsigned char* wsb = opq_p(p.ws);
     layer = opq_s(layer);
     const bool lat = (layer == DEPTH - 1) && which == 1;
     const bf16* A = (const bf16*)(wsb + WS_ACT); const bf16* Bt = (const bf16*)(wsb + WS_WFFO) + (size_t)(layer * 2 + which) * D * DFF;
-    if (lat) { EpiF32 E{(float*)(wsb + WS_Y), D}; run_gemm(lds, A, Bt, 32, D, DFF, 1, 0, E); }
-    else run_gemm_n2048_split(lds, A, Bt, DFF, (float*)(wsb + WS_Y), (float*)(wsb + WS_YP));
-}
-__device__ __forceinline__ void phase_inproj(const P& p, LAS unsigned char* lds, int layer) {
+    if (lat) { EpiF32 E{(float*)(wsb + WS_Y), D}; run_gemm(p.wv, lds, A, Bt, 32, D, DFF, 1, 0, E); }
+    else run_gemm_n2048_split(p.wv, lds, A, Bt, DFF, (float*)(wsb + WS_Y), (float*)(wsb + WS_YP));
+}
+__device__ __forceinline__ void phase_inproj(const PX& p, LAS unsigned char* lds, int layer) {
     unsigned char* wsb = opq_p(p.ws);
     layer = opq_s(layer);
     EpiB16 E{(bf16*)(wsb + WS_COLS), NINP};
-    run_gemm(lds, (const bf16*)(wsb + WS_H), (const bf16*)(wsb + WS_WIN) + (size_t)layer * NINP * D, 36, NINP, D, 0, 0, E);
-}
-__device__ __forceinline__ void phase_outproj(const P& p, LAS unsigned char* lds, int layer) {
+    run_gemm(p.wv, lds, (const bf16*)(wsb + WS_H), (const bf16*)(wsb + WS_WIN) + (size_t)layer * NINP * D, 36, NINP, D, 0, 0, E);
+}
+__device__ __forceinline__ void phase_outproj(const PX& p, LAS unsigned char* lds, int layer) {
     unsigned char* wsb = opq_p(p.ws);
     layer = opq_s(layer);
     const bool lat = (layer == DEPTH - 1);
     const bf16* A = (const bf16*)(wsb + WS_YMIX); const bf16* Bt = (const bf16*)(wsb + WS_WOUT) + (size_t)layer * D * D;
-    if (lat) { EpiF32 E{(float*)(wsb + WS_Y), D}; run_gemm(lds, A, Bt, 32, D, D, 1, 0, E); }
-    else run_gemm_n2048_split(lds, A, Bt, D, (float*)(wsb + WS_Y), (float*)(wsb + WS_YP));
-}
-
-__device__ __forceinline__ int lane_fresh() { unsigned ones = ~0u; asm volatile("" : "+s"(ones)); return (int)__builtin_amdgcn_mbcnt_hi(ones, __builtin_amdgcn_mbcnt_lo(ones, 0u)); }
+    if (lat) { EpiF32 E{(float*)(wsb + WS_Y), D}; run_gemm(p.wv, lds, A, Bt, 32, D, D, 1, 0, E); }
+    else run_gemm_n2048_split(p.wv, lds, A, Bt, D, (float*)(wsb + WS_Y), (float*)(wsb + WS_YP));
+}
+
 struct EpiLru {
     static constexpr bool PERM = false, AFTER_DRAIN = false;
     f32x2* AB; const bf16* U; const float* bg; const float* lam;
@@ -571,17 +572,17 @@
                         vt[4 * (size_t)PB] = (bf16)f2bf(v1[0]); vt[5 * (size_t)PB] = (bf16)f2bf(v1[1]); vt[6 * (size_t)PB] = (bf16)f2bf(v1[2]); vt[7 * (size_t)PB] = (bf16)f2bf(v1[3]); } } }
     }
 };
-__device__ __forceinline__ void phase_mgemm(const P& p, LAS unsigned char* lds, int layer) {
+__device__ __forceinline__ void phase_mgemm(const PX& p, LAS unsigned char* lds, int layer) {
     unsigned char* wsb = opq_p(p.ws);
     layer = opq_s(layer);
     { EpiB16 E{(bf16*)(wsb + WS_QUP), 768};
-      run_gemm(lds, (const bf16*)(wsb + WS_QN), (const bf16*)(wsb + WS_WQB) + (size_t)layer * 768 * 384, 36, 768, 384, 0, 0, E); }
+      run_gemm(p.wv, lds, (const bf16*)(wsb + WS_QN), (const bf16*)(wsb + WS_WQB) + (size_t)layer * 768 * 384, 36, 768, 384, 0, 0, E); }
     __syncthreads();
     { EpiKvup E{(bf16*)(wsb + WS_KMN), (bf16*)(wsb + WS_VTM)};
-      run_gemm(lds, (const bf16*)(wsb + WS_KVN), (const bf16*)(wsb + WS_WKVB) + (size_t)layer * 1024 * 256, 36, 1024, 256, 0, 148, E); }
+      run_gemm(p.wv, lds, (const bf16*)(wsb + WS_KVN), (const bf16*)(wsb + WS_WKVB) + (size_t)layer * 1024 * 256, 36, 1024, 256, 0, 148, E); }
     __syncthreads();
     { EpiLru E{(f32x2*)(wsb + WS_AB), (const bf16*)(wsb + WS_U), p.in[14] + (size_t)layer * 2 * 2 * 512, p.in[15] + (size_t)layer * 2 * 512};
-      run_gemm(lds, (const bf16*)(wsb + WS_U), (const bf16*)(wsb + WS_WG) + (size_t)layer * 2048 * 512, 36, 2048, 512, 0, 0, E); }
+      run_gemm(p.wv, lds, (const bf16*)(wsb + WS_U), (const bf16*)(wsb + WS_WG) + (size_t)layer * 2048 * 512, 36, 2048, 512, 0, 0, E); }
 }
 
 
@@ -601,10 +602,10 @@
         *(v4u*)(dst + (size_t)e * PB + ch * 8) = w; }
     LDS_WAIT(); asm volatile("" ::: "memory");
 }
-__device__ __forceinline__ void phase_prep(const P& p, LAS unsigned char* lds, int layer) {
+__device__ __forceinline__ void phase_prep(const PX& p, LAS unsigned char* lds, int layer) {
     unsigned char* wsb = opq_p(p.ws);
     layer = opq_s(layer);
-    const int tid = tid_opaque(), lane = tid & 63, wave = tid >> 6, G = gridDim.x, blk = blockIdx.x;
+    const int tid = tid_opaque(p.wv), lane = tid & 63, wave = tid >> 6, G = gridDim.x, blk = blockIdx.x;
     const int gw = wave * G + blk, NGW = NW * G;
     bf16* COLS = (bf16*)(wsb + WS_COLS); bf16* U = (bf16*)(wsb + WS_U); bf16* QN = (bf16*)(wsb + WS_QN); bf16* KVN = (bf16*)(wsb + WS_KVN);
     const float* rope = (const float*)(wsb + WS_ROPE);
@@ -675,10 +676,10 @@
           transpose_tok_item(s, NINP, d, scr, lane); } }
 }
 
-__device__ __forceinline__ void phase_prep2(const P& p, LAS unsigned char* lds, int layer) {
+__device__ __forceinline__ void phase_prep2(const PX& p, LAS unsigned char* lds, int layer) {
     unsigned char* wsb = opq_p(p.ws);
     layer = opq_s(layer);
-    const int tid = tid_opaque(), lane = tid & 63, wave = tid >> 6, G = gridDim.x, blk = blockIdx.x;
+    const int tid = tid_opaque(p.wv), lane = tid & 63, wave = tid >> 6, G = gridDim.x, blk = blockIdx.x;
     const int gw = wave * G + blk, NGW = NW * G;
     const bf16* COLS = (const bf16*)(wsb + WS_COLS); const bf16* U = (const bf16*)(wsb + WS_U);
     const bf16* QUP = (const bf16*)(wsb + WS_QUP); const bf16* KVUP = (const bf16*)(wsb + WS_KVUP);
@@ -885,10 +886,10 @@
             else *(v2u*)((bf16*)Ob + (size_t)qrow * os + d) = (v2u){cvtpk_s(a, b), cvtpk_s(cc, dd)}; }
 }
 
-__device__ __forceinline__ void phase_att(const P& p, LAS unsigned char* lds, int layer) {
+__device__ __forceinline__ void phase_att(const PX& p, LAS unsigned char* lds, int layer) {
     unsigned char* wsb = opq_p(p.ws);
     layer = opq_s(layer);
-    const int tid = tid_opaque(), lane = tid & 63, wave = __builtin_amdgcn_readfirstlane(tid >> 6), G = gridDim.x, blk = blockIdx.x;
+    const int tid = tid_opaque(p.wv), lane = tid & 63, wave = __builtin_amdgcn_readfirstlane(tid >> 6), G = gridDim.x, blk = blockIdx.x;
     const int gw = wave * G + blk;
     const bool last = layer == DEPTH - 1;
     const bf16* COLS = (const bf16*)(wsb + WS_COLS);
@@ -913,23 +914,22 @@
         const int xcd = u & 7, j = u >> 3, grp = xcd * 4 + (j >> 3), qb = j & 7, b = grp >> 3, hh = grp & 7, q0 = CTX + qb * 256;
         const size_t rb = (size_t)b * PB;
         attn_unit<96, 64, 0, false>(lds, QUP + rb * 768 + hh * 96, 768, KMN + rb * 512 + hh * 64, 512, COLS + rb * NINP + C_MKR, NINP, (const float*)(wsb + WS_ROPE) + SEQ * 64, VTM + ((size_t)b * 512 + hh * 64) * PB, YMIX + rb * 2048 + 512 + hh * 64, 2048, q0, 36, 0.10206207261596575f, 0.f, tid);
-        for (int vh = 0; vh < 2; ++vh)
-            attn_unit<64, 64, 0, true>(lds, COLS + rb * NINP + C_DQ + hh * 64, NINP, COLS + rb * NINP + C_DK + hh * 64, NINP, nullptr, 0, nullptr, VTD + ((size_t)b * 512 + (hh >> 1) * 128 + vh * 64) * PB, DIFFO + rb * 1024 + hh * 128 + vh * 64, 1024, q0, 36, 0.125f, 0.f, tid);
+        attn_unit<64, 128, 0, true>(lds, COLS + rb * NINP + C_DQ + hh * 64, NINP, COLS + rb * NINP + C_DK + hh * 64, NINP, nullptr, 0, nullptr, VTD + ((size_t)b * 512 + (hh >> 1) * 128) * PB, DIFFO + rb * 1024 + hh * 128, 1024, q0, 36, 0.125f, 0.f, tid);
         attn_unit<64, 64, 1, false>(lds, COLS + rb * NINP + C_GQ + hh * 64, NINP, COLS + rb * NINP + C_GK + (hh >> 2) * 64, NINP, nullptr, 0, nullptr, VTG + ((size_t)b * 128 + (hh >> 2) * 64) * PB, YMIX + rb * 2048 + 1536 + hh * 64, 2048, q0, 0, 0.125f, p.in[22][layer * 8 + hh], tid);
     }
     if (!last) {
         for (int u = blk; u < 96; u += G) { const int kind = u >> 5, b = (u >> 3) & 3, hh = u & 7; const size_t rb = (size_t)b * PB;
             if (kind == 0) attn_unit<96, 64, 0, false>(lds, QUP + rb * 768 + hh * 96, 768, KMN + rb * 512 + hh * 64, 512, COLS + rb * NINP + C_MKR, NINP, nullptr, VTM + ((size_t)b * 512 + hh * 64) * PB, YMIX + rb * 2048 + 512 + hh * 64, 2048, 0, 4, 0.10206207261596575f, 0.f, tid);
-            else if (kind == 1) { for (int vh = 0; vh < 2; ++vh) attn_unit<64, 64, 0, true>(lds, COLS + rb * NINP + C_DQ + hh * 64, NINP, COLS + rb * NINP + C_DK + hh * 64, NINP, nullptr, 0, nullptr, VTD + ((size_t)b * 512 + (hh >> 1) * 128 + vh * 64) * PB, DIFFO + rb * 1024 + hh * 128 + vh * 64, 1024, 0, 4, 0.125f, 0.f, tid); }
+            else if (kind == 1) attn_unit<64, 128, 0, true>(lds, COLS + rb * NINP + C_DQ + hh * 64, NINP, COLS + rb * NINP + C_DK + hh * 64, NINP, nullptr, 0, nullptr, VTD + ((size_t)b * 512 + (hh >> 1) * 128) * PB, DIFFO + rb * 1024 + hh * 128, 1024, 0, 4, 0.125f, 0.f, tid);
             else attn_unit<64, 64, 1, false>(lds, COLS + rb * NINP + C_GQ + hh * 64, NINP, COLS + rb * NINP + C_GK + (hh >> 2) * 64, NINP, nullptr, 0, nullptr, VTG + ((size_t)b * 128 + (hh >> 2) * 64) * PB, YMIX + rb * 2048 + 1536 + hh * 64, 2048, 0, 0, 0.125f, p.in[22][layer * 8 + hh], tid);
         }
     }
 }
 
-__device__ __forceinline__ void phase_mixfin(const P& p, LAS unsigned char* lds, int layer) {
+__device__ __forceinline__ void phase_mixfin(const PX& p, LAS unsigned char* lds, int layer) {
     layer = opq_s(layer);
     unsigned char* wsb = opq_p(p.ws);
-    const int tid = tid_opaque(), lane = tid & 63, wave = tid >> 6, G = gridDim.x, blk = blockIdx.x;
+    const int tid = tid_opaque(p.wv), lane = tid & 63, wave = tid >> 6, G = gridDim.x, blk = blockIdx.x;
     const int gw = wave * G + blk, NGW = NW * G;
     const bool last = layer == DEPTH - 1;
     const bf16* COLS = (const bf16*)(wsb + WS_COLS); bf16* YMIX = (bf16*)(wsb + WS_YMIX); const float* DIFFO = (const float*)(wsb + WS_DIFFO);
@@ -984,6 +984,7 @@
     if ((++_sp & 255u) == 0u) { if (xb_ld(&(bar)[XB_TMO])) break; if (_sp > XB_SPIN_CAP) { atomicAdd(&(bar)[XB_TMO], 1u); break; } } } } while (0)
 
 struct XcdBarrier {
+    int wv;
     unsigned* bar; unsigned x;
     volatile LAS unsigned* st;
 };
@@ -1010,7 +1011,7 @@
 __device__ __forceinline__ void xcd_barrier(const XcdBarrier& b) {
     asm volatile("s_waitcnt vmcnt(0)" ::: "memory");
     __syncthreads();
-    if (threadIdx.x == 0) {
+    if (b.wv == 0 && lane_fresh() == 0) {
         unsigned* bar = b.bar; const unsigned bx = xb_xcc_id();
         __builtin_amdgcn_s_waitcnt(0);
         unsigned nloc = b.st[0], nx = b.st[1];
@@ -1043,34 +1044,36 @@
 __global__ void __launch_bounds__(NT, 2) k_mega(P p) {
     extern __shared__ __attribute__((aligned(16))) unsigned char lds_raw[];
     LAS unsigned char* lds = (LAS unsigned char*)lds_raw;
+    const int wv = __builtin_amdgcn_readfirstlane((int)threadIdx.x >> 6);
     const KP kp = (KP)__builtin_amdgcn_kernarg_segment_ptr();
     for (int u = threadIdx.x; u < (LDS_BYTES - LDSCTL_OFF) / 4; u += NT) ((LAS unsigned*)(lds + LDSCTL_OFF))[u] = 0u;
     __syncthreads();
     unsigned* barw = (unsigned*)(p.ws + WS_CTL) + CW_BAR;
     XcdBarrier bar = xcd_barrier_post(barw, (volatile LAS unsigned*)(lds + MISC_OFF) + 8);
+    bar.wv = wv;
 #define GB() xcd_barrier(bar)
-    phase_pro1(load_P(kp), lds); GB();
-    phase_pro2(load_P(kp)); GB();
+    phase_pro1(load_P(kp, wv), lds); GB();
+    phase_pro2(load_P(kp, wv)); GB();
     for (int l = 0; l < DEPTH; ++l) {
         for (int which = 0; which < 2; ++which) {
-            phase_ffn_in(load_P(kp), lds, l, which); GB();
-            phase_ffn_out(load_P(kp), lds, l, which); GB();
-            phase_post(load_P(kp), l, which == 0 ? 0 : 2); GB();
+            phase_ffn_in(load_P(kp, wv), lds, l, which); GB();
+            phase_ffn_out(load_P(kp, wv), lds, l, which); GB();
+            phase_post(load_P(kp, wv), l, which == 0 ? 0 : 2); GB();
             if (which == 0) {
-                phase_inproj(load_P(kp), lds, l); GB();
-                phase_prep(load_P(kp), lds, l); GB();
-                phase_mgemm(load_P(kp), lds, l); GB();
-                phase_att(load_P(kp), lds, l); GB();
-                phase_mixfin(load_P(kp), lds, l); GB();
-                phase_outproj(load_P(kp), lds, l); GB();
-                phase_post(load_P(kp), l, 1); GB();
+                phase_inproj(load_P(kp, wv), lds, l); GB();
+                phase_prep(load_P(kp, wv), lds, l); GB();
+                phase_mgemm(load_P(kp, wv), lds, l); GB();
+                phase_att(load_P(kp, wv), lds, l); GB();
+                phase_mixfin(load_P(kp, wv), lds, l); GB();
+                phase_outproj(load_P(kp, wv), lds, l); GB();
+                phase_post(load_P(kp, wv), l, 1); GB();
             }
         }
     }
 #undef GB
     if (__hip_atomic_load(barw + XB_TMO, __ATOMIC_RELAXED, __HIP_MEMORY_SCOPE_AGENT) != 0u) {
         const float q = __builtin_nanf("");
-        for (size_t i = (size_t)blockIdx.x * NT + threadIdx.x; i < (size_t)NB * SEQ * D; i += (size_t)gridDim.x * NT) p.out[i] = q;
+        for (size_t i = (size_t)blockIdx.x * NT + tid_opaque(wv); i < (size_t)NB * SEQ * D; i += (size_t)gridDim.x * NT) p.out[i] = q;
     }
 }
 
```

New measurement: 8.468 ms. -2.2%, faster.
